# Kernel tuning notes

Measured on AMD Instinct MI355X. Metric: run time of the kernel, lower is better.

## Reference

```python
"""Hybrid diffusion / flow-matching backbone over latent tokens: DEPTH post-norm (DeepNorm) layers,
each a single adaLN-modulated mixer sub-layer whose mixing width is split into four parallel head
groups that all read the same modulated input through ONE combined input projection:
  A: grouped-query attention, per-head RMS-normalised q/k, 2-D axial rotary, swept in 128-query blocks
  B: differential attention (two softmax maps, learned lambda, per-head RMSNorm), 2-D axial rotary
  C: 2-D neighbourhood attention (8x16 clamped window, gathered per grid row, learned relative bias)
  D: bidirectional S5 diagonal complex state-space layer (ZOH, associative scan) + GELU + GLU
Every group output is multiplied by its own SiLU gate path, the groups are concatenated and sent
through ONE output projection. Context tokens are an un-noised prefix processed by the same weights:
context reads only context; latent queries read latent keys plus all context keys in one softmax;
the latent S5 scans start from the final context states of the matching direction.

Inputs:  x (BATCH, SEQ, D_MODEL), c (BATCH, D_MODEL), ctx (BATCH, CTX_LEN, D_MODEL), c_ctx (D_MODEL,),
         per-layer parameters stacked on a leading DEPTH axis.
Output:  latent stream (BATCH, SEQ, D_MODEL).
"""
import math
import jax, jax.numpy as jnp
from jax import lax
import numpy as np

D_MODEL = 1024
BATCH = 4
SEQ = 4096
DEPTH = 4

GRID_W = 64
CTX_LEN = 256
HEAD_DIM = 64
A_HEADS = 4
A_KV_HEADS = 2
B_HEADS = 4
B_QK_DIM = HEAD_DIM // 2
C_HEADS = 4
NA_KH = 8
NA_KW = 16
S5_GROUPS = 16
S5_GROUP_CH = 16
S5_STATE = 64
S5_DT_MIN = 1e-3
S5_DT_MAX = 1e-1

A_WIDTH = A_HEADS * HEAD_DIM
A_KV_WIDTH = A_KV_HEADS * HEAD_DIM
B_WIDTH = B_HEADS * HEAD_DIM
C_WIDTH = C_HEADS * HEAD_DIM
S5_WIDTH = S5_GROUPS * S5_GROUP_CH
MIX_WIDTH = A_WIDTH + B_WIDTH + C_WIDTH + S5_WIDTH
IN_SIZES = (A_WIDTH, A_KV_WIDTH, A_KV_WIDTH, A_WIDTH,
            B_WIDTH, B_WIDTH, B_WIDTH, B_WIDTH,
            C_WIDTH, C_WIDTH, C_WIDTH, C_WIDTH,
            S5_WIDTH, S5_WIDTH)
IN_WIDTH = sum(IN_SIZES)
IN_SPLITS = tuple(int(s) for s in np.cumsum(IN_SIZES)[:-1])

Q_BLOCK = 128
ROPE_BASE = 10000.0
RMS_EPS = 1e-6
LN_EPS = 1e-5
DEEPNORM_ALPHA = (2 * DEPTH) ** 0.25
DEEPNORM_BETA = (8 * DEPTH) ** -0.25


def rms_norm(x, g):
    xf = x.astype(jnp.float32)
    y = xf * lax.rsqrt(jnp.mean(xf * xf, axis=-1, keepdims=True) + RMS_EPS)
    return (y * g).astype(x.dtype)


def layer_norm(x, g, b):
    xf = x.astype(jnp.float32)
    mu = jnp.mean(xf, axis=-1, keepdims=True)
    var = jnp.mean(jnp.square(xf - mu), axis=-1, keepdims=True)
    return ((xf - mu) * lax.rsqrt(var + LN_EPS) * g + b).astype(x.dtype)


def softmax32(s):
    return jax.nn.softmax(s.astype(jnp.float32), axis=-1)


def rope_1d(x, pos):
    half = x.shape[-1] // 2
    inv = ROPE_BASE ** (-jnp.arange(half, dtype=jnp.float32) / half)
    ang = pos.astype(jnp.float32)[:, None] * inv
    cos, sin = jnp.cos(ang).astype(x.dtype), jnp.sin(ang).astype(x.dtype)
    x1, x2 = x[..., :half], x[..., half:]
    return jnp.concatenate([x1 * cos - x2 * sin, x1 * sin + x2 * cos], axis=-1)


def rope_2d(x, row, col):
    h = x.shape[-1] // 2
    return jnp.concatenate([rope_1d(x[..., :h], row), rope_1d(x[..., h:], col)], axis=-1)


def split_heads(t, n):
    b, s, _ = t.shape
    return t.reshape(b, s, n, -1).transpose(0, 2, 1, 3)


def merge_heads(t):
    b, n, s, d = t.shape
    return t.transpose(0, 2, 1, 3).reshape(b, s, n * d)


def sweep_query_blocks(fn, qs):
    def to_blocks(q):
        qb = q.reshape(q.shape[:-2] + (q.shape[-2] // Q_BLOCK, Q_BLOCK, q.shape[-1]))
        return jnp.moveaxis(qb, -3, 0)
    out = lax.map(fn, tuple(to_blocks(q) for q in qs))
    out = jnp.moveaxis(out, 0, -3)
    return out.reshape(out.shape[:-3] + (-1, out.shape[-1]))


def attend(q, k, v, scale):
    p = softmax32(jnp.einsum('bkrqd,bktd->bkrqt', q, k) * scale).astype(v.dtype)
    return jnp.einsum('bkrqt,bktd->bkrqd', p, v)


def gqa_mixer(q_l, k_l, v_l, q_c, k_c, v_c, qn_g, kn_g, row, col, need_ctx):
    rep = A_HEADS // A_KV_HEADS
    scale = HEAD_DIM ** -0.5
    q = rope_2d(rms_norm(split_heads(q_l, A_HEADS), qn_g), row, col)
    k = rope_2d(rms_norm(split_heads(k_l, A_KV_HEADS), kn_g), row, col)
    v = split_heads(v_l, A_KV_HEADS)
    kc = rms_norm(split_heads(k_c, A_KV_HEADS), kn_g)
    vc = split_heads(v_c, A_KV_HEADS)
    k_all = jnp.concatenate([k, kc], axis=2)
    v_all = jnp.concatenate([v, vc], axis=2)

    def group(t):
        b, _, s, d = t.shape
        return t.reshape(b, A_KV_HEADS, rep, s, d)

    def ungroup(o):
        return o.reshape(o.shape[0], A_HEADS, o.shape[3], o.shape[4])

    o = sweep_query_blocks(lambda qs: attend(qs[0], k_all, v_all, scale), (group(q),))
    y_lat = merge_heads(ungroup(o))
    y_ctx = None
    if need_ctx:
        qc = group(rms_norm(split_heads(q_c, A_HEADS), qn_g))
        y_ctx = merge_heads(ungroup(attend(qc, kc, vc, scale)))
    return y_lat, y_ctx


def diff_attend(q1, q2, k1, k2, v, lam, scale):
    p1 = softmax32(jnp.einsum('bhqd,bhtd->bhqt', q1, k1) * scale)
    p2 = softmax32(jnp.einsum('bhqd,bhtd->bhqt', q2, k2) * scale)
    return jnp.einsum('bhqt,bhtd->bhqd', (p1 - lam * p2).astype(v.dtype), v)


def diff_mixer(q_l, k_l, v_l, q_c, k_c, v_c, lq1, lk1, lq2, lk2, subln_g, lam_init, row, col, need_ctx):
    scale = B_QK_DIM ** -0.5
    f32 = jnp.float32
    q = split_heads(q_l, B_HEADS)
    k = split_heads(k_l, B_HEADS)
    v = split_heads(v_l, B_HEADS)
    q1, q2 = rope_2d(q[..., :B_QK_DIM], row, col), rope_2d(q[..., B_QK_DIM:], row, col)
    k1, k2 = rope_2d(k[..., :B_QK_DIM], row, col), rope_2d(k[..., B_QK_DIM:], row, col)
    qc = split_heads(q_c, B_HEADS)
    kc = split_heads(k_c, B_HEADS)
    vc = split_heads(v_c, B_HEADS)
    kc1, kc2 = kc[..., :B_QK_DIM], kc[..., B_QK_DIM:]
    k1_all = jnp.concatenate([k1, kc1], axis=2)
    k2_all = jnp.concatenate([k2, kc2], axis=2)
    v_all = jnp.concatenate([v, vc], axis=2)
    lam = (jnp.exp(jnp.sum(lq1.astype(f32) * lk1.astype(f32)))
           - jnp.exp(jnp.sum(lq2.astype(f32) * lk2.astype(f32))) + lam_init)

    def post(o):
        return merge_heads(rms_norm(o, subln_g) * (1.0 - lam_init))

    o = sweep_query_blocks(
        lambda qs: diff_attend(qs[0], qs[1], k1_all, k2_all, v_all, lam, scale), (q1, q2))
    y_lat = post(o)
    y_ctx = None
    if need_ctx:
        y_ctx = post(diff_attend(qc[..., :B_QK_DIM], qc[..., B_QK_DIM:], kc1, kc2, vc, lam, scale))
    return y_lat, y_ctx


def na_mixer(q_l, k_l, v_l, q_c, k_c, v_c, rpb, need_ctx):
    bsz, seq, _ = q_l.shape
    rows = seq // GRID_W
    kh = min(NA_KH, rows)
    scale = HEAD_DIM ** -0.5
    q = split_heads(q_l, C_HEADS)
    k = split_heads(k_l, C_HEADS)
    v = split_heads(v_l, C_HEADS)
    kc = split_heads(k_c, C_HEADS)
    vc = split_heads(v_c, C_HEADS)

    def grid(t):
        return t.reshape(t.shape[0], t.shape[1], rows, GRID_W, t.shape[-1])

    qg, kg, vg = grid(q), grid(k), grid(v)
    wcol = jnp.arange(GRID_W)
    col_start = jnp.clip(wcol - NA_KW // 2, 0, GRID_W - NA_KW)
    col_idx = col_start[:, None] + jnp.arange(NA_KW)[None, :]
    dc_idx = col_idx - wcol[:, None] + (NA_KW - 1)

    def row_fn(args):
        r, q_row = args
        rs = jnp.clip(r - kh // 2, 0, rows - kh)
        k_win = lax.dynamic_slice_in_dim(kg, rs, kh, axis=2)[:, :, :, col_idx]
        v_win = lax.dynamic_slice_in_dim(vg, rs, kh, axis=2)[:, :, :, col_idx]
        dr_idx = rs + jnp.arange(kh) - r + (NA_KH - 1)
        bias = rpb[:, dr_idx[None, :, None], dc_idx[:, None, :]]
        s_win = jnp.einsum('bhwd,bhiwjd->bhwij', q_row, k_win) * scale + bias
        s_ctx = jnp.einsum('bhwd,bhtd->bhwt', q_row, kc) * scale
        b_, h_, w_ = s_win.shape[:3]
        p = softmax32(jnp.concatenate([s_win.reshape(b_, h_, w_, kh * NA_KW), s_ctx], axis=-1)).astype(v.dtype)
        p_win = p[..., :kh * NA_KW].reshape(b_, h_, w_, kh, NA_KW)
        p_ctx = p[..., kh * NA_KW:]
        return (jnp.einsum('bhwij,bhiwjd->bhwd', p_win, v_win)
                + jnp.einsum('bhwt,bhtd->bhwd', p_ctx, vc))

    out = lax.map(row_fn, (jnp.arange(rows), jnp.moveaxis(qg, 2, 0)))
    out = jnp.moveaxis(out, 0, 2).reshape(q.shape)
    y_lat = merge_heads(out)
    y_ctx = None
    if need_ctx:
        y_ctx = merge_heads(attend(split_heads(q_c, C_HEADS)[:, :, None], kc, vc, scale)[:, :, 0])
    return y_lat, y_ctx


def s5_discretise(a_re, a_im, log_dt, b_re, b_im):
    f32 = jnp.float32
    lam = lax.complex(a_re.astype(f32), a_im.astype(f32))
    dt = jnp.exp(log_dt.astype(f32))[:, None]
    lam_bar = jnp.exp(lam * dt)
    b = lax.complex(b_re.astype(f32), b_im.astype(f32))
    b_bar = ((lam_bar - 1.0) / lam)[..., None] * b
    return lam_bar, b_bar


def _ssm_combine(e1, e2):
    a1, b1 = e1
    a2, b2 = e2
    return a1 * a2, a2 * b1 + b2


def s5_scan(u, lam_bar, b_bar, h0, reverse):
    bu = jnp.einsum('gpc,blgc->blgp', b_bar, u.astype(jnp.complex64))
    if reverse:
        bu = jnp.flip(bu, axis=1)
    if h0 is not None:
        bu = bu.at[:, 0].add(lam_bar * h0)
    a = jnp.broadcast_to(lam_bar, bu.shape)
    _, h = lax.associative_scan(_ssm_combine, (a, bu), axis=1)
    h_last = h[:, -1]
    if reverse:
        h = jnp.flip(h, axis=1)
    return h, h_last


def s5_mixer(u_l, u_c, a_re, a_im, log_dt, b_re, b_im, c_re, c_im, d_skip, w_glu, need_ctx):
    f32 = jnp.float32

    def to_groups(u):
        return u.reshape(u.shape[0], u.shape[1], S5_GROUPS, S5_GROUP_CH)

    ug, ucg = to_groups(u_l), to_groups(u_c)
    disc_f = s5_discretise(a_re[0], a_im[0], log_dt[0], b_re[0], b_im[0])
    disc_b = s5_discretise(a_re[1], a_im[1], log_dt[1], b_re[1], b_im[1])
    c_f = lax.complex(c_re[0].astype(f32), c_im[0].astype(f32))
    c_b = lax.complex(c_re[1].astype(f32), c_im[1].astype(f32))

    def readout(h_f, h_b, u):
        y = (jnp.einsum('gcp,blgp->blgc', c_f, h_f).real
             + jnp.einsum('gcp,blgp->blgc', c_b, h_b).real)
        y = y.reshape(u.shape).astype(u.dtype) + d_skip * u
        z = jax.nn.gelu(y) @ w_glu
        z_val, z_gate = jnp.split(z, 2, axis=-1)
        return z_val * jax.nn.sigmoid(z_gate)

    hc_f, hf_last = s5_scan(ucg, disc_f[0], disc_f[1], None, False)
    hc_b, hb_last = s5_scan(ucg, disc_b[0], disc_b[1], None, True)
    hl_f, _ = s5_scan(ug, disc_f[0], disc_f[1], hf_last, False)
    hl_b, _ = s5_scan(ug, disc_b[0], disc_b[1], hb_last, True)
    y_lat = readout(hl_f, hl_b, u_l)
    y_ctx = readout(hc_f, hc_b, u_c) if need_ctx else None
    return y_lat, y_ctx


def hybrid_layer(x, ctx, c, c_ctx, row, col, layer_idx, need_ctx,
                 w_ada, b_ada, w_in, w_out, ln_g, ln_b, qn_g, kn_g,
                 lq1, lk1, lq2, lk2, subln_g, rpb,
                 a_re, a_im, log_dt, b_re, b_im, c_re, c_im, d_skip, w_glu):
    silu = jax.nn.silu
    shift, scale, gate = jnp.split(silu(c) @ w_ada + b_ada, 3, axis=-1)
    shift_c, scale_c, gate_c = jnp.split(silu(c_ctx) @ w_ada + b_ada, 3, axis=-1)
    h = x * (1.0 + scale[:, None]) + shift[:, None]
    hc = ctx * (1.0 + scale_c) + shift_c
    (aq, ak, av, ag, bq, bk, bv, bg, cq, ck, cv, cg, du, dg) = jnp.split(h @ w_in, IN_SPLITS, axis=-1)
    (aqc, akc, avc, agc, bqc, bkc, bvc, bgc, cqc, ckc, cvc, cgc, duc, dgc) = jnp.split(
        hc @ w_in, IN_SPLITS, axis=-1)
    lam_init = 0.8 - 0.6 * math.exp(-0.3 * layer_idx)

    ya, ya_c = gqa_mixer(aq, ak, av, aqc, akc, avc, qn_g, kn_g, row, col, need_ctx)
    yb, yb_c = diff_mixer(bq, bk, bv, bqc, bkc, bvc, lq1, lk1, lq2, lk2, subln_g, lam_init, row, col, need_ctx)
    yc, yc_c = na_mixer(cq, ck, cv, cqc, ckc, cvc, rpb, need_ctx)
    yd, yd_c = s5_mixer(du, duc, a_re, a_im, log_dt, b_re, b_im, c_re, c_im, d_skip, w_glu, need_ctx)

    y = jnp.concatenate([ya * silu(ag), yb * silu(bg), yc * silu(cg), yd * silu(dg)], axis=-1) @ w_out
    x_new = layer_norm(DEEPNORM_ALPHA * x + gate[:, None] * y, ln_g, ln_b)
    ctx_new = None
    if need_ctx:
        y_c = jnp.concatenate([ya_c * silu(agc), yb_c * silu(bgc), yc_c * silu(cgc), yd_c * silu(dgc)],
                              axis=-1) @ w_out
        ctx_new = layer_norm(DEEPNORM_ALPHA * ctx + gate_c * y_c, ln_g, ln_b)
    return x_new, ctx_new


def setup_inputs(seed: int = 0) -> dict:
    key = jax.random.key(seed)
    ks = jax.random.split(key, 27)
    f32 = jnp.float32

    def nrm(k, shape, s):
        return s * jax.random.normal(k, shape, f32)

    G, P, CH = S5_GROUPS, S5_STATE, S5_GROUP_CH
    return {
        "x": nrm(ks[0], (BATCH, SEQ, D_MODEL), 1.0),
        "c": nrm(ks[1], (BATCH, D_MODEL), 1.0),
        "ctx": nrm(ks[2], (BATCH, CTX_LEN, D_MODEL), 1.0),
        "c_ctx": nrm(ks[3], (D_MODEL,), 1.0),
        "w_ada": nrm(ks[4], (DEPTH, D_MODEL, 3 * D_MODEL), 0.5 * D_MODEL ** -0.5),
        "b_ada": nrm(ks[5], (DEPTH, 3 * D_MODEL), 0.01),
        "w_in": nrm(ks[6], (DEPTH, D_MODEL, IN_WIDTH), D_MODEL ** -0.5),
        "w_out": nrm(ks[7], (DEPTH, MIX_WIDTH, D_MODEL), DEEPNORM_BETA * MIX_WIDTH ** -0.5),
        "ln_g": 1.0 + nrm(ks[8], (DEPTH, D_MODEL), 0.01),
        "ln_b": nrm(ks[9], (DEPTH, D_MODEL), 0.01),
        "qn_g": 1.0 + nrm(ks[10], (DEPTH, HEAD_DIM), 0.01),
        "kn_g": 1.0 + nrm(ks[11], (DEPTH, HEAD_DIM), 0.01),
        "lam_q1": nrm(ks[12], (DEPTH, B_QK_DIM), 0.1),
        "lam_k1": nrm(ks[13], (DEPTH, B_QK_DIM), 0.1),
        "lam_q2": nrm(ks[14], (DEPTH, B_QK_DIM), 0.1),
        "lam_k2": nrm(ks[15], (DEPTH, B_QK_DIM), 0.1),
        "subln_g": 1.0 + nrm(ks[16], (DEPTH, HEAD_DIM), 0.01),
        "na_rpb": nrm(ks[17], (DEPTH, C_HEADS, 2 * NA_KH - 1, 2 * NA_KW - 1), 0.02),
        "s5_a_re": -0.5 + nrm(ks[18], (DEPTH, 2, G, P), 0.01),
        "s5_a_im": math.pi * jnp.arange(P, dtype=f32) + nrm(ks[19], (DEPTH, 2, G, P), 0.01),
        "s5_log_dt": jax.random.uniform(ks[20], (DEPTH, 2, G), f32,
                                        math.log(S5_DT_MIN), math.log(S5_DT_MAX)),
        "s5_b_re": nrm(ks[21], (DEPTH, 2, G, P, CH), (2 * CH) ** -0.5),
        "s5_b_im": nrm(ks[22], (DEPTH, 2, G, P, CH), (2 * CH) ** -0.5),
        "s5_c_re": nrm(ks[23], (DEPTH, 2, G, CH, P), (2 * P) ** -0.5),
        "s5_c_im": nrm(ks[24], (DEPTH, 2, G, CH, P), (2 * P) ** -0.5),
        "s5_d": nrm(ks[25], (DEPTH, S5_WIDTH), 0.5),
        "w_glu": nrm(ks[26], (DEPTH, S5_WIDTH, 2 * S5_WIDTH), S5_WIDTH ** -0.5),
    }


def reference(x, c, ctx, c_ctx, w_ada, b_ada, w_in, w_out, ln_g, ln_b, qn_g, kn_g,
              lam_q1, lam_k1, lam_q2, lam_k2, subln_g, na_rpb,
              s5_a_re, s5_a_im, s5_log_dt, s5_b_re, s5_b_im, s5_c_re, s5_c_im, s5_d, w_glu):
    seq = x.shape[1]
    t = jnp.arange(seq, dtype=jnp.int32)
    row, col = t // GRID_W, t % GRID_W
    for l in range(DEPTH):
        x, ctx = hybrid_layer(
            x, ctx, c, c_ctx, row, col, l, l < DEPTH - 1,
            w_ada[l], b_ada[l], w_in[l], w_out[l], ln_g[l], ln_b[l], qn_g[l], kn_g[l],
            lam_q1[l], lam_k1[l], lam_q2[l], lam_k2[l], subln_g[l], na_rpb[l],
            s5_a_re[l], s5_a_im[l], s5_log_dt[l], s5_b_re[l], s5_b_im[l], s5_c_re[l], s5_c_im[l],
            s5_d[l], w_glu[l])
    return x
```

## Files before the change

kernel.hip:

```cpp
#include <hip/hip_runtime.h>
#include <hip/hip_cooperative_groups.h>
#include <cstdint>
#include <cstdio>
#include <math.h>
namespace cg = cooperative_groups;

constexpr int D = 1024, NB = 4, S = 4096, NL = 4, GW = 64, CT = 256;
constexpr int T = S + CT;
constexpr int MT = NB * T;
constexpr int NP = 3328;
constexpr int AQ = 0, AK = 256, AV = 384, AG = 512, BQ = 768, BK = 1024, BV = 1280, BG = 1536, CQ = 1792, CK = 2048, CV = 2304, CG = 2560, DU = 2816, DG = 3072;
constexpr float RMS_EPS = 1e-6f, LN_EPS = 1e-5f;
constexpr float ALPHA = 1.681792830507429f;
constexpr float LOG2E = 1.4426950408889634f;
constexpr float C2A = 0.125f * LOG2E;
constexpr float C2B = 0.17677669529663687f * LOG2E;
constexpr int NCH = T / 64;
constexpr int NWAVES = 8, NTHR = 512;

typedef unsigned short bf16_t;
typedef float f32x4 __attribute__((ext_vector_type(4)));
typedef unsigned u32x4 __attribute__((ext_vector_type(4)));
typedef unsigned u32x2 __attribute__((ext_vector_type(2)));
#define LAS __attribute__((address_space(3)))
__device__ __forceinline__ float bf2f(bf16_t v) { return __uint_as_float(((unsigned)v) << 16); }
__device__ __forceinline__ unsigned f2bf_u(float f) { unsigned u = __float_as_uint(f); return (u + 0x7fffu + ((u >> 16) & 1u)) >> 16; }
__device__ __forceinline__ bf16_t f2bf(float f) { return (bf16_t)f2bf_u(f); }
__device__ __forceinline__ unsigned pk2(float lo, float hi) { return f2bf_u(lo) | (f2bf_u(hi) << 16); }
__device__ __forceinline__ float silu_f(float v) { return v / (1.f + __expf(-v)); }
__device__ __forceinline__ float sigm_f(float v) { return 1.f / (1.f + __expf(-v)); }
__device__ __forceinline__ float gelu_tanh(float v) { return 0.5f * v * (1.f + tanhf(0.7978845608028654f * (v + 0.044715f * v * v * v))); }

__device__ __forceinline__ int opaque_v(int x) { asm volatile("" : "+v"(x)); return x; }
__device__ __forceinline__ int opaque_s(int x) { asm volatile("" : "+s"(x)); return x; }
struct Params {
    const float *x, *c, *ctx, *c_ctx, *w_ada, *b_ada, *w_in, *w_out, *ln_g, *ln_b, *qn_g, *kn_g, *lq1, *lk1, *lq2, *lk2, *subln_g, *rpb;
    const float *a_re, *a_im, *log_dt, *b_re, *b_im, *c_re, *c_im, *s5_d, *w_glu;
    float* xl;
    float* xc;
    float* mod;
    float* tabA;
    float* tabB;
    bf16_t* Win_t;
    bf16_t* Wout_t;
    bf16_t* Wglu_t;
    bf16_t* A;
    bf16_t* P;
    bf16_t* ys5;
    float* Sbuf;
    bf16_t* Hinb;
    bf16_t* Ttab; bf16_t* Etab; bf16_t* Ftab; float* apow; float* lampow;
    unsigned* ctl;
    float* disc;
    float* lamv;
};
struct KArgs { const float* in[27]; float* out; unsigned char* ws; };
constexpr size_t al256(size_t x) { return (x + 255) & ~(size_t)255; }
constexpr size_t O_CTL = 0, O_XC = O_CTL + (1 << 20), O_MOD = O_XC + al256((size_t)NB * CT * D * 4), O_TABA = O_MOD + al256((size_t)NL * 5 * 3 * D * 4), O_TABB = O_TABA + 8192,
    O_WIN = O_TABB + 4096, O_WOUT = O_WIN + al256((size_t)NL * NP * D * 2), O_WGLU = O_WOUT + al256((size_t)NL * D * D * 2), O_A = O_WGLU + al256((size_t)NL * 512 * 256 * 2),
    O_P = O_A + al256((size_t)MT * D * 2), O_YS5 = O_P + al256((size_t)MT * NP * 2), O_SBUF = O_YS5 + al256((size_t)MT * 256 * 2), O_HINB = O_SBUF + al256((size_t)NB * 16 * 272 * 256 * 4), O_TTAB = O_HINB + al256((size_t)NB * 16 * 272 * 256 * 2),
    O_ETAB = O_TTAB + al256((size_t)NL * 16 * 31 * 256 * 2), O_FTAB = O_ETAB + al256((size_t)NL * 16 * 2 * 128 * 256 * 2), O_LAM16 = O_FTAB + al256((size_t)NL * 16 * 2 * 256 * 128 * 2),
    O_LAMPOW = O_LAM16 + al256((size_t)NL * 2 * 16 * 64 * 32 * 4), O_SMALL = O_LAMPOW + al256((size_t)NL * 2 * 16 * 64 * 34 * 4);
constexpr int SM_N[18] = {NL * D, NL * D, NL * 64, NL * 64, NL * 32, NL * 32, NL * 32, NL * 32, NL * 64, NL * 4 * 15 * 31, NL * 2 * 16 * 64, NL * 2 * 16 * 64, NL * 2 * 16, NL * 2 * 16 * 64 * 16, NL * 2 * 16 * 64 * 16, NL * 2 * 16 * 16 * 64, NL * 2 * 16 * 16 * 64, NL * 256};
constexpr int sm_off(int i) { int o = 0; for (int k = 0; k < i; ++k) o += (SM_N[k] + 63) & ~63; return o; }
constexpr size_t O_DISC = O_SMALL + al256((size_t)sm_off(18) * 4);
constexpr size_t O_LAMV = O_DISC + al256((size_t)NL * 2 * 16 * 64 * 34 * 4);
constexpr size_t O_END = O_LAMV + 256;
template <class Tp> __device__ __forceinline__ Tp* opaque_p(Tp* x) { asm volatile("" : "+s"(x)); return x; }
__device__ __forceinline__ Params make_params(const KArgs& ka, bool prologue) {
    Params p;
    const float** f = (const float**)&p;
    if (prologue) { for (int i = 0; i < 27; ++i) f[i] = ka.in[i]; }
    else {
        for (int i = 0; i < 27; ++i) f[i] = nullptr;
        const float* sm = (const float*)(opaque_p(ka.ws) + O_SMALL);
        p.ln_g = sm + sm_off(0); p.ln_b = sm + sm_off(1); p.qn_g = sm + sm_off(2); p.kn_g = sm + sm_off(3); p.lq1 = sm + sm_off(4); p.lk1 = sm + sm_off(5); p.lq2 = sm + sm_off(6); p.lk2 = sm + sm_off(7);
        p.subln_g = sm + sm_off(8); p.rpb = sm + sm_off(9); p.a_re = sm + sm_off(10); p.a_im = sm + sm_off(11); p.log_dt = sm + sm_off(12); p.b_re = sm + sm_off(13); p.b_im = sm + sm_off(14);
        p.c_re = sm + sm_off(15); p.c_im = sm + sm_off(16); p.s5_d = sm + sm_off(17);
    }
    unsigned char* ws = opaque_p(ka.ws);
    p.xl = opaque_p(ka.out); p.xc = (float*)(ws + O_XC); p.mod = (float*)(ws + O_MOD); p.tabA = (float*)(ws + O_TABA); p.tabB = (float*)(ws + O_TABB);
    p.Win_t = (bf16_t*)(ws + O_WIN); p.Wout_t = (bf16_t*)(ws + O_WOUT); p.Wglu_t = (bf16_t*)(ws + O_WGLU); p.A = (bf16_t*)(ws + O_A); p.P = (bf16_t*)(ws + O_P);
    p.ys5 = (bf16_t*)(ws + O_YS5); p.Sbuf = (float*)(ws + O_SBUF); p.Hinb = (bf16_t*)(ws + O_HINB); p.Ttab = (bf16_t*)(ws + O_TTAB); p.Etab = (bf16_t*)(ws + O_ETAB); p.Ftab = (bf16_t*)(ws + O_FTAB); p.apow = (float*)(ws + O_LAM16); p.lampow = (float*)(ws + O_LAMPOW); p.ctl = (unsigned*)(ws + O_CTL); p.disc = (float*)(ws + O_DISC); p.lamv = (float*)(ws + O_LAMV);
    return p;
}
__device__ __forceinline__ float* xrow(const Params& p, int m) { const int b = m / T, t = m - b * T; return t < S ? p.xl + ((size_t)b * S + t) * D : p.xc + ((size_t)b * CT + (t - S)) * D; }
__device__ __forceinline__ int modrow(int m) { const int b = m / T, t = m - b * T; return t < S ? b : 4; }
namespace pg8 {
#define PG8_LAS __attribute__((address_space(3)))
typedef unsigned short bf16_t;
typedef short bf16x8 __attribute__((ext_vector_type(8)));
typedef float f32x4 __attribute__((ext_vector_type(4)));
typedef unsigned u32x4 __attribute__((ext_vector_type(4)));
constexpr int BM = 256, BK = 64, HALF = 128, HTB = HALF * BK * 2  , STAGE_BYTES = 8 * HTB, NXCD = 8, WGM = 8;

__host__ __device__ __forceinline__ int lds_byte(int r, int c) { const int st = (r >> 4) * 2 + (c >> 5), rr = r & 15, cc = c & 31, ob = rr * 64 + cc * 2; return st * 1024 + (ob ^ (((ob >> 9) & 1) << 5)); }
__host__ __device__ __forceinline__ void stage_rc(int b, int& R, int& C) { const int st = b / 1024, sb = b % 1024, swz = sb ^ (((sb >> 9) & 1) << 5); R = (st >> 1) * 16 + swz / 64; C = (st & 1) * 32 + (swz % 64) / 2; }
__host__ __device__ __forceinline__ int perm32(int rho) { const int n = rho >> 4, i = rho & 15; return 8 * (i >> 2) + 4 * n + (i & 3); }

struct Unit { int pm, pn; };
struct Gemm { const bf16_t* A; const bf16_t* Bt; int M, N, K; };

struct StaticOrder {
    int nM, nN, nwg, G, c;
    __host__ __device__ void init(int M, int N, int G_, int c_) { nM = M / BM; nN = N / BM; nwg = nM * nN; G = G_; c = c_; }
    __host__ __device__ bool next(int i, Unit& u) const {
        const long L = (long)i * G + c; if (L >= nwg) return false;
        int wgid = (int)L; { const int q = nwg / NXCD, r = nwg % NXCD, xcd = wgid % NXCD, off = wgid / NXCD; wgid = (xcd < r ? xcd * (q + 1) : r * (q + 1) + (xcd - r) * q) + off; }
        const int nig = WGM * nN, gid = wgid / nig, fm = gid * WGM, gsz = (nM - fm) < WGM ? (nM - fm) : WGM;
        u.pm = fm + ((wgid % nig) % gsz); u.pn = (wgid % nig) / gsz; return true;
    }
    __device__ __forceinline__ void a_ready(const Unit&) const {}
    __device__ __forceinline__ void done(const Unit&) const {}
};

__device__ __forceinline__ unsigned cvt_pk_bf16(float lo, float hi) { unsigned r; asm volatile("v_cvt_pk_bf16_f32 %0, %1, %2" : "=v"(r) : "v"(lo), "v"(hi)); return r; }
typedef float f32x2 __attribute__((ext_vector_type(2)));
template <class Epi, class Sched, bool ALIGN_EPI = false, bool SP2 = false>
__device__ __forceinline__ void gemm_phase(PG8_LAS unsigned char* lds, const Gemm g, const Sched& S, const Epi& E, int tid_in) {
    const int tid = tid_in, wid = __builtin_amdgcn_readfirstlane(tid >> 6), lane = tid & 63, wr = wid >> 2, wc = wid & 3, fr = lane & 15, fq = lane >> 4;
    const int K = g.K, nt = K / BK;
    unsigned voffA[2], voffB[2];
#pragma unroll
    for (int i = 0; i < 2; ++i) { int R, C; stage_rc(tid * 16 + i * 8192, R, C); const int Rb = Epi::PERM ? ((R & ~31) + perm32(R & 31)) : R;
        voffA[i] = (unsigned)(R * K + C) * 2u; voffB[i] = (unsigned)(Rb * K + C) * 2u; }
    const size_t kstep = (size_t)(BK * 2);
    const size_t hstep = (size_t)HALF * K * 2;
    const size_t tstep = 2 * hstep;
    const unsigned ldsw = (unsigned)wid * 1024u;
    const int aoff = lds_byte(wr * 64 + fr, fq * 8), boff = lds_byte(wc * 32 + fr, fq * 8);
#define PG8_SA(b, h) (((b) * 2 + (h)) * HTB)
#define PG8_SB(b, h) ((4 + (b) * 2 + (h)) * HTB)
#define PG8_STAGE(bufoff, gbase, voff) do { _Pragma("unroll") for (int _i = 0; _i < 2; ++_i) \
        __builtin_amdgcn_global_load_lds((const unsigned*)((const char*)(gbase) + (voff)[_i]), (PG8_LAS unsigned*)(lds + (bufoff) + ldsw + _i * 8192), 16, 0, 0); } while (0)
#define PG8_LDA(dst, b, h) do { _Pragma("unroll") for (int m = 0; m < 4; ++m) _Pragma("unroll") for (int k = 0; k < 2; ++k) dst[m][k] = *(const PG8_LAS bf16x8*)(lds + PG8_SA(b, h) + aoff + m * 2048 + k * 1024); } while (0)
#define PG8_LDB(dst, b, h) do { _Pragma("unroll") for (int n = 0; n < 2; ++n) _Pragma("unroll") for (int k = 0; k < 2; ++k) dst[n][k] = *(const PG8_LAS bf16x8*)(lds + PG8_SB(b, h) + boff + n * 2048 + k * 1024); } while (0)
#define PG8_MMA(ai, bj, At, Bt) do { __builtin_amdgcn_s_setprio(1); _Pragma("unroll") for (int m = 0; m < 4; ++m) _Pragma("unroll") for (int n = 0; n < 2; ++n) _Pragma("unroll") for (int k = 0; k < 2; ++k) \
        acc[ai][bj][m][n] = __builtin_amdgcn_mfma_f32_16x16x32_bf16(Bt[n][k], At[m][k], acc[ai][bj][m][n], 0, 0, 0); __builtin_amdgcn_s_setprio(0); } while (0)
#define PG8_WAIT_V(n) asm volatile("s_waitcnt vmcnt(" #n ")" ::: "memory")
#define PG8_WAIT_L(n) asm volatile("s_waitcnt lgkmcnt(" #n ")" ::: "memory")
#define PG8_BAR __builtin_amdgcn_s_barrier()
#define PG8_SCHED __builtin_amdgcn_sched_barrier(0)
    Unit cur, nxt; int ui = 0;
    if (!S.next(0, cur)) return;
    f32x4 acc[2][2][4][2];
#pragma unroll
    for (int a = 0; a < 2; ++a)
#pragma unroll
        for (int b = 0; b < 2; ++b)
#pragma unroll
            for (int m = 0; m < 4; ++m)
#pragma unroll
                for (int n = 0; n < 2; ++n) acc[a][b][m][n] = (f32x4){0.f, 0.f, 0.f, 0.f};
    bf16x8 At[4][2], B0[2][2], B1[2][2];
    const char* cA = (const char*)g.A + (size_t)cur.pm * tstep; const char* cB = (const char*)g.Bt + (size_t)cur.pn * tstep;
    S.a_ready(cur);
    if constexpr (SP2) {
        PG8_STAGE(PG8_SB(0, 0), cB, voffB); PG8_STAGE(PG8_SB(0, 1), cB + hstep, voffB); PG8_STAGE(PG8_SA(0, 0), cA, voffA); PG8_STAGE(PG8_SA(0, 1), cA + hstep, voffA);
        if (wr == 1) PG8_BAR;
        PG8_WAIT_V(2); PG8_BAR;
        PG8_STAGE(PG8_SB(1, 0), cB + kstep, voffB); PG8_STAGE(PG8_SA(1, 0), cA + kstep, voffA); PG8_STAGE(PG8_SB(1, 1), cB + hstep + kstep, voffB);
        PG8_WAIT_V(6); PG8_BAR;
    } else {
        PG8_STAGE(PG8_SB(0, 0), cB, voffB); PG8_STAGE(PG8_SA(0, 0), cA, voffA); PG8_STAGE(PG8_SB(0, 1), cB + hstep, voffB); PG8_STAGE(PG8_SA(0, 1), cA + hstep, voffA);
        if (wr == 1) PG8_BAR;
        PG8_WAIT_V(4); PG8_BAR;
        PG8_STAGE(PG8_SB(1, 0), cB + kstep, voffB); PG8_STAGE(PG8_SA(1, 0), cA + kstep, voffA); PG8_STAGE(PG8_SB(1, 1), cB + hstep + kstep, voffB);
        PG8_WAIT_V(6); PG8_BAR;
    }
    for (;;) {
        const bool has_next = S.next(ui + 1, nxt);
        const char* nA = has_next ? (const char*)g.A + (size_t)nxt.pm * tstep : cA; const char* nB = has_next ? (const char*)g.Bt + (size_t)nxt.pn * tstep : cB;
        for (int t = 0; t < nt; t += 2) {
            const bool last = (t == nt - 2);
            const char* a1 = cA + (size_t)(t + 1) * kstep;
            const char* a2 = last ? nA : cA + (size_t)(t + 2) * kstep; const char* b2 = last ? nB : cB + (size_t)(t + 2) * kstep;
            const char* a3 = a2 + kstep; const char* b3 = b2 + kstep;
            if (last && has_next) S.a_ready(nxt);
            if constexpr (SP2) {
            PG8_LDB(B0, 0, 0); PG8_LDB(B1, 0, 1); PG8_SCHED; PG8_LDA(At, 0, 0); PG8_STAGE(PG8_SA(1, 1), a1 + hstep, voffA);
            PG8_WAIT_V(8); PG8_WAIT_L(0); PG8_BAR; PG8_MMA(0, 0, At, B0); PG8_MMA(0, 1, At, B1); PG8_BAR; PG8_SCHED;
            PG8_LDA(At, 0, 1); PG8_STAGE(PG8_SB(0, 0), b2, voffB); PG8_STAGE(PG8_SB(0, 1), b2 + hstep, voffB); PG8_STAGE(PG8_SA(0, 0), a2, voffA);
            PG8_WAIT_V(8); PG8_WAIT_L(0); PG8_BAR; PG8_MMA(1, 0, At, B0); PG8_MMA(1, 1, At, B1); PG8_BAR; PG8_SCHED;
            PG8_LDB(B0, 1, 0); PG8_LDB(B1, 1, 1); PG8_SCHED; PG8_LDA(At, 1, 0); PG8_STAGE(PG8_SA(0, 1), a2 + hstep, voffA);
            PG8_WAIT_V(8); PG8_WAIT_L(0); PG8_BAR; PG8_MMA(0, 0, At, B0); PG8_MMA(0, 1, At, B1); PG8_BAR; PG8_SCHED;
            PG8_LDA(At, 1, 1); PG8_STAGE(PG8_SB(1, 0), b3, voffB); PG8_STAGE(PG8_SB(1, 1), b3 + hstep, voffB); PG8_STAGE(PG8_SA(1, 0), a3, voffA);
            PG8_WAIT_V(8); PG8_WAIT_L(0); PG8_BAR; PG8_MMA(1, 0, At, B0); PG8_MMA(1, 1, At, B1); PG8_BAR; PG8_SCHED;
            } else {
            PG8_LDB(B0, 0, 0); PG8_SCHED; PG8_LDA(At, 0, 0); PG8_STAGE(PG8_SA(1, 1), a1 + hstep, voffA);
            PG8_WAIT_L(8); PG8_BAR; PG8_WAIT_L(0); PG8_MMA(0, 0, At, B0); PG8_BAR; PG8_SCHED;
            PG8_LDB(B1, 0, 1); PG8_STAGE(PG8_SB(0, 0), b2, voffB);
            PG8_BAR; PG8_WAIT_L(0); PG8_MMA(0, 1, At, B1); PG8_BAR;
            PG8_LDA(At, 0, 1); PG8_STAGE(PG8_SA(0, 0), a2, voffA);
            PG8_BAR; PG8_WAIT_L(0); PG8_MMA(1, 0, At, B0); PG8_BAR; PG8_SCHED;
            PG8_STAGE(PG8_SB(0, 1), b2 + hstep, voffB);
            PG8_WAIT_V(6); PG8_BAR; PG8_MMA(1, 1, At, B1); PG8_BAR;
            PG8_LDB(B0, 1, 0); PG8_SCHED; PG8_LDA(At, 1, 0); PG8_STAGE(PG8_SA(0, 1), a2 + hstep, voffA);
            PG8_WAIT_L(8); PG8_BAR; PG8_WAIT_L(0); PG8_MMA(0, 0, At, B0); PG8_BAR; PG8_SCHED;
            PG8_LDB(B1, 1, 1); PG8_STAGE(PG8_SB(1, 0), b3, voffB);
            PG8_BAR; PG8_WAIT_L(0); PG8_MMA(0, 1, At, B1); PG8_BAR;
            PG8_LDA(At, 1, 1); PG8_STAGE(PG8_SA(1, 0), a3, voffA);
            PG8_BAR; PG8_WAIT_L(0); PG8_MMA(1, 0, At, B0); PG8_BAR; PG8_SCHED;
            PG8_STAGE(PG8_SB(1, 1), b3 + hstep, voffB);
            PG8_WAIT_V(6); PG8_BAR; PG8_MMA(1, 1, At, B1); PG8_BAR;
            }
        }
        if constexpr (ALIGN_EPI) { if (wr == 0) PG8_BAR; }
        if constexpr (!Epi::AFTER_DRAIN) { E(acc, cur, wr, wc, fr, fq); S.done(cur); }
        if (!has_next) break;
#pragma unroll
        for (int a = 0; a < 2; ++a)
#pragma unroll
            for (int b = 0; b < 2; ++b)
#pragma unroll
                for (int m = 0; m < 4; ++m)
#pragma unroll
                    for (int n = 0; n < 2; ++n) acc[a][b][m][n] = (f32x4){0.f, 0.f, 0.f, 0.f};
        cur = nxt; cA = nA; cB = nB; ++ui;
        if constexpr (ALIGN_EPI) { if (wr == 1) PG8_BAR; }
    }
    PG8_WAIT_V(0);
    if constexpr (!ALIGN_EPI) { if (wr == 0) PG8_BAR; }
    PG8_BAR;
    if constexpr (Epi::AFTER_DRAIN) { E.fused(acc, cur, wr, wc, fr, fq, lds, wid, lane); S.done(cur); }
#undef PG8_SA
#undef PG8_SB
#undef PG8_STAGE
#undef PG8_LDA
#undef PG8_LDB
#undef PG8_MMA
#undef PG8_WAIT_V
#undef PG8_WAIT_L
#undef PG8_BAR
#undef PG8_SCHED
}
}
namespace pg8 {
struct EpiInProj {
    static constexpr bool PERM = true, AFTER_DRAIN = false;
    ::bf16_t* P; const float* tabA; const float* tabB; const float* qn_g; const float* kn_g;
    __device__ __forceinline__ void operator()(const f32x4 (&acc)[2][2][4][2], const Unit& u, int wr_, int wc_, int fr_, int fq_) const {
        const int fr = opaque_v(fr_), fq = opaque_v(fq_), wr = opaque_s(wr_), wc = opaque_s(wc_);
        const int pn = u.pn, m0 = u.pm * BM; const int t0 = m0 % T; const bool lat = t0 < S;
        int type = 0; float qs = 1.f; const float* g = nullptr;
        if (pn == 0) { type = 3; qs = C2A; g = qn_g; }
        else if (pn == 1) { if (wc < 2) { type = 3; g = kn_g; } }
        else if (pn == 2 || pn == 6 || pn == 10 || pn == 12) type = 1;
        else if (pn == 3) { type = 4; qs = C2B; }
        else if (pn == 4) type = 4;
        else if (pn == 7) { type = 2; qs = C2A; }
        ::bf16_t* base = P + (size_t)(m0 + wr * 64 + fr) * NP + 256 * pn + 64 * wc + 8 * fq;
        f32x4 gv[2][2];
        if (type == 3) {
#pragma unroll
            for (int bj = 0; bj < 2; ++bj)
#pragma unroll
                for (int n = 0; n < 2; ++n) gv[bj][n] = *(const f32x4*)(g + 32 * bj + 16 * n + 4 * fq);
        }
#pragma unroll
        for (int ai = 0; ai < 2; ++ai) {
            const int prow = (t0 >> 6) + 2 * ai + wr;
#pragma unroll
            for (int m = 0; m < 4; ++m) {
                f32x4 v[2][2];
#pragma unroll
                for (int bj = 0; bj < 2; ++bj)
#pragma unroll
                    for (int n = 0; n < 2; ++n) v[bj][n] = acc[ai][bj][m][n];
                const int pcol = 16 * m + fr;
                if (type == 1) {
#pragma unroll
                    for (int bj = 0; bj < 2; ++bj)
#pragma unroll
                        for (int n = 0; n < 2; ++n)
#pragma unroll
                            for (int e = 0; e < 4; ++e) v[bj][n][e] = silu_f(v[bj][n][e]);
                } else if (type == 2) {
#pragma unroll
                    for (int bj = 0; bj < 2; ++bj)
#pragma unroll
                        for (int n = 0; n < 2; ++n) v[bj][n] = v[bj][n] * qs;
                } else if (type == 3) {
                    float ss = 0.f;
#pragma unroll
                    for (int bj = 0; bj < 2; ++bj)
#pragma unroll
                        for (int n = 0; n < 2; ++n) ss += (v[bj][n][0] * v[bj][n][0] + v[bj][n][1] * v[bj][n][1]) + (v[bj][n][2] * v[bj][n][2] + v[bj][n][3] * v[bj][n][3]);
                    ss += __shfl_xor(ss, 16); ss += __shfl_xor(ss, 32);
                    const float rs = rsqrtf(ss * (1.f / 64.f) + RMS_EPS);
#pragma unroll
                    for (int bj = 0; bj < 2; ++bj)
#pragma unroll
                        for (int n = 0; n < 2; ++n) v[bj][n] = v[bj][n] * rs * gv[bj][n];
                    if (lat) {
#pragma unroll
                        for (int bj = 0; bj < 2; ++bj) {
                            const int pos = bj == 0 ? prow : pcol;
                            const f32x4 t0v = *(const f32x4*)(tabA + (pos * 16 + 4 * fq) * 2), t1v = *(const f32x4*)(tabA + (pos * 16 + 4 * fq) * 2 + 4);
                            const float cs[4] = {t0v[0], t0v[2], t1v[0], t1v[2]}, sn[4] = {t0v[1], t0v[3], t1v[1], t1v[3]};
#pragma unroll
                            for (int e = 0; e < 4; ++e) { const float x1 = v[bj][0][e], x2 = v[bj][1][e]; v[bj][0][e] = x1 * cs[e] - x2 * sn[e]; v[bj][1][e] = x1 * sn[e] + x2 * cs[e]; }
                        }
                    }
                    if (qs != 1.f) {
#pragma unroll
                        for (int bj = 0; bj < 2; ++bj)
#pragma unroll
                            for (int n = 0; n < 2; ++n) v[bj][n] = v[bj][n] * qs;
                    }
                } else if (type == 4) {
                    if (lat) {
                        const int pos = (fq >> 1) == 0 ? prow : pcol;
                        const f32x4 t0v = *(const f32x4*)(tabB + (pos * 8 + 4 * (fq & 1)) * 2), t1v = *(const f32x4*)(tabB + (pos * 8 + 4 * (fq & 1)) * 2 + 4);
                        const float cs[4] = {t0v[0], t0v[2], t1v[0], t1v[2]}, sn[4] = {t0v[1], t0v[3], t1v[1], t1v[3]};
#pragma unroll
                        for (int bj = 0; bj < 2; ++bj)
#pragma unroll
                            for (int e = 0; e < 4; ++e) { const float x1 = v[bj][0][e], x2 = v[bj][1][e]; v[bj][0][e] = x1 * cs[e] - x2 * sn[e]; v[bj][1][e] = x1 * sn[e] + x2 * cs[e]; }
                    }
                    if (qs != 1.f) {
#pragma unroll
                        for (int bj = 0; bj < 2; ++bj)
#pragma unroll
                            for (int n = 0; n < 2; ++n) v[bj][n] = v[bj][n] * qs;
                    }
                }
                ::bf16_t* rowp = base + (size_t)(ai * HALF + m * 16) * NP;
#pragma unroll
                for (int bj = 0; bj < 2; ++bj) {
                    u32x4 w; w.x = cvt_pk_bf16(v[bj][0][0], v[bj][0][1]); w.y = cvt_pk_bf16(v[bj][0][2], v[bj][0][3]); w.z = cvt_pk_bf16(v[bj][1][0], v[bj][1][1]); w.w = cvt_pk_bf16(v[bj][1][2], v[bj][1][3]);
                    *(u32x4*)(rowp + 32 * bj) = w;
                }
            }
        }
    }
};
struct EpiOutProj {
    static constexpr bool PERM = false, AFTER_DRAIN = false;
    float* xl; float* xc; const float* mod_l;
    __device__ __forceinline__ void operator()(const f32x4 (&acc)[2][2][4][2], const Unit& u, int wr_, int wc_, int fr_, int fq_) const {
        const int fr = opaque_v(fr_), fq = opaque_v(fq_), wr = opaque_s(wr_), wc = opaque_s(wc_);
        const int m0 = u.pm * BM; const int b = m0 / T, t0 = m0 - b * T;
        float* xb = t0 < S ? xl + ((size_t)b * S + t0) * D : xc + ((size_t)b * CT + (t0 - S)) * D;
        const float* gate = mod_l + (size_t)(t0 < S ? b : 4) * 3 * D + 2 * D;
        const int col0 = u.pn * BM + wc * 32 + 4 * fq;
        f32x4 gv[2][2];
#pragma unroll
        for (int bj = 0; bj < 2; ++bj)
#pragma unroll
            for (int n = 0; n < 2; ++n) gv[bj][n] = *(const f32x4*)(gate + col0 + bj * HALF + n * 16);
#pragma unroll
        for (int ai = 0; ai < 2; ++ai)
#pragma unroll
            for (int m = 0; m < 4; ++m) {
                float* xr = xb + (size_t)(ai * HALF + wr * 64 + m * 16 + fr) * D + col0;
#pragma unroll
                for (int bj = 0; bj < 2; ++bj)
#pragma unroll
                    for (int n = 0; n < 2; ++n) { const f32x4 xv = *(const f32x4*)(xr + bj * HALF + n * 16); *(f32x4*)(xr + bj * HALF + n * 16) = xv * ALPHA + gv[bj][n] * acc[ai][bj][m][n]; }
            }
    }
};
struct EpiGlu {
    static constexpr bool PERM = true, AFTER_DRAIN = false;
    ::bf16_t* Y; const ::bf16_t* P;
    __device__ __forceinline__ void operator()(const f32x4 (&acc)[2][2][4][2], const Unit& u, int wr_, int wc_, int fr_, int fq_) const {
        const int fr = opaque_v(fr_), fq = opaque_v(fq_), wr = opaque_s(wr_), wc = opaque_s(wc_);
        const int m0 = u.pm * BM, col8 = 128 * u.pn + 32 * wc + 8 * fq;
#pragma unroll
        for (int ai = 0; ai < 2; ++ai)
#pragma unroll
            for (int m = 0; m < 4; ++m) {
                const size_t row = (size_t)(m0 + ai * HALF + wr * 64 + m * 16 + fr);
                const u32x4 gt = *(const u32x4*)(P + row * NP + DG + col8);
                float o[8];
#pragma unroll
                for (int n = 0; n < 2; ++n)
#pragma unroll
                    for (int e = 0; e < 4; ++e) { const float v = acc[ai][0][m][n][e], g = acc[ai][1][m][n][e]; o[4 * n + e] = v * sigm_f(g); }
                u32x4 w;
#pragma unroll
                for (int e = 0; e < 4; ++e) { const float ga = __uint_as_float(gt[e] << 16), gb = __uint_as_float(gt[e] & 0xffff0000u); w[e] = cvt_pk_bf16(o[2 * e] * ga, o[2 * e + 1] * gb); }
                *(u32x4*)(Y + row * D + 768 + col8) = w;
            }
    }
};
}
__device__ __forceinline__ float wave_sum(float v) {
#pragma unroll
    for (int o = 1; o < 64; o <<= 1) v += __shfl_xor(v, o);
    return v;
}
__device__ __forceinline__ void transpose_item(const float* W, int K, int N, bf16_t* WT, int kb, int nphys0, int lbase, int pt, LAS float* scr, int lane) {
    const int k0 = 64 * kb;
#pragma unroll 8
    for (int i = 0; i < 32; ++i) { const int kk = 2 * i + (lane >> 5); scr[kk * 33 + (lane & 31)] = W[(size_t)(k0 + kk) * N + lbase + (lane & 31)]; }
    asm volatile("s_waitcnt lgkmcnt(0)" ::: "memory");
    const int c = lane & 7;
#pragma unroll
    for (int j = 0; j < 4; ++j) {
        const int n = (lane >> 3) + 8 * j; const int fq = n >> 3, nn = (n >> 2) & 1, e = n & 3;
        const int lo = pt == 0 ? n : pt == 1 ? 16 * nn + 4 * fq + e : 16 * (fq >> 1) + 8 * nn + 4 * (fq & 1) + e;
        const LAS float* s = scr + (8 * c) * 33 + lo;
        u32x4 o; o.x = pk2(s[0 * 33], s[1 * 33]); o.y = pk2(s[2 * 33], s[3 * 33]); o.z = pk2(s[4 * 33], s[5 * 33]); o.w = pk2(s[6 * 33], s[7 * 33]);
        *(u32x4*)(WT + (size_t)(nphys0 + n) * K + k0 + 8 * c) = o;
    }
    asm volatile("s_waitcnt lgkmcnt(0)" ::: "memory");
}
__device__ __forceinline__ void phase_prologue(const Params& p, const KArgs& ka, LAS unsigned char* lds, int gw, int ngw, int wave, int lane) {
    {
        float* sm = (float*)(ka.ws + O_SMALL);
#pragma unroll
        for (int i = 0; i < 18; ++i) { const float* src = ka.in[8 + i]; float* dst = sm + sm_off(i); for (int e = gw * 64 + lane; e < SM_N[i]; e += ngw * 64) dst[e] = src[e]; }
    }
    LAS float* sc5 = (LAS float*)lds;
    LAS float* scr = (LAS float*)(lds + 20480 + wave * 9216);
    for (int i = threadIdx.x; i < 5 * D; i += NTHR) { const float v = i < 4 * D ? p.c[i] : p.c_ctx[i - 4 * D]; sc5[i] = v / (1.f + expf(-v)); }
    __syncthreads();
    for (int it = gw; it < NL * 48; it += ngw) {
        const int l = it / 48, j = (it % 48) * 64 + lane;
        const float* w = p.w_ada + (size_t)l * D * 3 * D + j;
        float a0 = 0.f, a1 = 0.f, a2 = 0.f, a3 = 0.f, a4 = 0.f;
#pragma unroll 8
        for (int k = 0; k < D; ++k) { const float wv = w[(size_t)k * 3 * D]; a0 += sc5[k] * wv; a1 += sc5[D + k] * wv; a2 += sc5[2 * D + k] * wv; a3 += sc5[3 * D + k] * wv; a4 += sc5[4 * D + k] * wv; }
        const float bb = p.b_ada[l * 3 * D + j]; float* o = p.mod + (size_t)l * 5 * 3 * D + j;
        o[0] = a0 + bb; o[3 * D] = a1 + bb; o[6 * D] = a2 + bb; o[9 * D] = a3 + bb; o[12 * D] = a4 + bb;
    }
    if (gw == 0 && lane < NL) {
        float d1 = 0.f, d2 = 0.f;
        for (int i = 0; i < 32; ++i) { d1 += p.lq1[lane * 32 + i] * p.lk1[lane * 32 + i]; d2 += p.lq2[lane * 32 + i] * p.lk2[lane * 32 + i]; }
        p.lamv[lane] = expf(d1) - expf(d2) + (0.8f - 0.6f * expf(-0.3f * (float)lane));
    }
    for (int i = gw * 64 + lane; i < 64 * 16 + 64 * 8; i += ngw * 64) {
        if (i < 1024) { const int pos = i >> 4, k = i & 15; const float an = (float)pos * powf(10000.f, -(float)k / 16.f); p.tabA[2 * i] = cosf(an); p.tabA[2 * i + 1] = sinf(an); }
        else { const int j = i - 1024, pos = j >> 3, k = j & 7; const float an = (float)pos * powf(10000.f, -(float)k / 8.f); p.tabB[2 * j] = cosf(an); p.tabB[2 * j + 1] = sinf(an); }
    }
    constexpr int I_IN = 16 * 104, I_OUT = 16 * 32, I_GLU = 4 * 16, I_L = I_IN + I_OUT + I_GLU;
    for (int it = gw; it < NL * I_L; it += ngw) {
        const int l = it / I_L; int r = it % I_L;
        if (r < I_IN) {
            const int kb = r / 104, nb = r % 104, c = 32 * nb, pn = c >> 8, bj = (c >> 7) & 1, wc = (c >> 5) & 3;
            const int pt = (pn == 0 || (pn == 1 && wc < 2)) ? 1 : (pn == 3 || pn == 4) ? 2 : 0;
            transpose_item(p.w_in + (size_t)l * D * NP, D, NP, p.Win_t + (size_t)l * NP * D, kb, c, 256 * pn + 64 * wc + 32 * bj, pt, scr, lane);
        } else if ((r -= I_IN) < I_OUT) {
            const int kb = r / 32, nb = r % 32;
            transpose_item(p.w_out + (size_t)l * D * D, D, D, p.Wout_t + (size_t)l * D * D, kb, 32 * nb, 32 * nb, 0, scr, lane);
        } else {
            r -= I_OUT; const int kb = r / 16, nb = r % 16, c = 32 * nb, pn = c >> 8, bj = (c >> 7) & 1, wc = (c >> 5) & 3;
            transpose_item(p.w_glu + (size_t)l * 256 * 512, 256, 512, p.Wglu_t + (size_t)l * 512 * 256, kb, c, 256 * bj + 128 * pn + 32 * wc, 0, scr, lane);
        }
    }
}
__device__ __forceinline__ void phase_rows(const Params& p, int l_prev, int l_next, int gw, int ngw, int lane) {
    for (int m = gw; m < MT; m += ngw) {
        const int b = m / T, t = m - b * T; const bool lat = t < S;
        if (l_next == NL && !lat) continue;
        float* xr = lat ? p.xl + ((size_t)b * S + t) * D : p.xc + ((size_t)b * CT + (t - S)) * D;
        f32x4 v[4];
        if (l_prev < 0) {
            const float* src = lat ? p.x + ((size_t)b * S + t) * D : p.ctx + ((size_t)b * CT + (t - S)) * D;
#pragma unroll
            for (int j = 0; j < 4; ++j) { v[j] = *(const f32x4*)(src + 4 * lane + 256 * j); *(f32x4*)(xr + 4 * lane + 256 * j) = v[j]; }
        } else {
            float s = 0.f;
#pragma unroll
            for (int j = 0; j < 4; ++j) { v[j] = *(const f32x4*)(xr + 4 * lane + 256 * j); s += (v[j][0] + v[j][1]) + (v[j][2] + v[j][3]); }
            const float mean = wave_sum(s) * (1.f / D); float q = 0.f;
#pragma unroll
            for (int j = 0; j < 4; ++j) { v[j] = v[j] - mean; q += (v[j][0] * v[j][0] + v[j][1] * v[j][1]) + (v[j][2] * v[j][2] + v[j][3] * v[j][3]); }
            const float rstd = rsqrtf(wave_sum(q) * (1.f / D) + LN_EPS);
#pragma unroll
            for (int j = 0; j < 4; ++j) {
                const f32x4 g = *(const f32x4*)(p.ln_g + l_prev * D + 4 * lane + 256 * j), be = *(const f32x4*)(p.ln_b + l_prev * D + 4 * lane + 256 * j);
                v[j] = v[j] * rstd * g + be; *(f32x4*)(xr + 4 * lane + 256 * j) = v[j];
            }
        }
        if (l_next < NL) {
            const float* md = p.mod + ((size_t)l_next * 5 + (lat ? b : 4)) * 3 * D;
            bf16_t* ar = p.A + (size_t)m * D;
#pragma unroll
            for (int j = 0; j < 4; ++j) {
                const f32x4 sh = *(const f32x4*)(md + 4 * lane + 256 * j), sc = *(const f32x4*)(md + D + 4 * lane + 256 * j);
                const f32x4 h = v[j] * (sc + 1.f) + sh;
                u32x2 w; w.x = pk2(h[0], h[1]); w.y = pk2(h[2], h[3]); *(u32x2*)(ar + 4 * lane + 256 * j) = w;
            }
        }
    }
}
namespace att {
typedef short bf16x8 __attribute__((ext_vector_type(8)));
typedef short s16x4 __attribute__((ext_vector_type(4)));
typedef float f32x16 __attribute__((ext_vector_type(16)));
typedef float f32x2_t __attribute__((ext_vector_type(2)));
typedef __bf16 bf16x2_t __attribute__((ext_vector_type(2)));
constexpr int SLOT = 16384, L_RING = 0, L_OST = 49152, L_WSF = L_OST + 8 * 8192, L_RPB = L_WSF + 8 * 256, L_END = L_RPB + 2048;
constexpr float THR = 6.f;
#define ATT_MFMA(a, b, c) __builtin_amdgcn_mfma_f32_32x32x16_bf16(a, b, c, 0, 0, 0)
#define ATT_WAIT_BAR(N) asm volatile("s_waitcnt vmcnt(" #N ") lgkmcnt(0)\n\ts_barrier" ::: "memory")
__device__ __forceinline__ int crow(int r, int hi) { return (r & 3) + 8 * (r >> 2) + 4 * hi; }
__device__ __forceinline__ unsigned cvtpk(float lo, float hi) { f32x2_t v = {lo, hi}; bf16x2_t b = __builtin_convertvector(v, bf16x2_t); return __builtin_bit_cast(unsigned, b); }
__device__ __forceinline__ void glds16(const void* g, unsigned lds_base) {
    unsigned sv; asm volatile("s_mov_b32 %0, m0\n\ts_mov_b32 m0, %2\n\ts_nop 0\n\tglobal_load_lds_dwordx4 %1, off\n\ts_mov_b32 m0, %0" : "=&s"(sv) : "v"(g), "s"(lds_base) : "memory"); }
#define ATT_MX3(a, b, c) __builtin_fmaxf(__builtin_fmaxf((a), (b)), (c))
__device__ __forceinline__ float rowmax(const f32x16& p0, const f32x16& p1) {
    float a = ATT_MX3(p0[0], p0[1], p1[0]), b = ATT_MX3(p0[2], p0[3], p1[1]); a = ATT_MX3(a, p1[2], p1[3]);
#pragma unroll
    for (int r = 4; r < 16; r += 4) { a = ATT_MX3(a, p0[r], p0[r + 1]); b = ATT_MX3(b, p0[r + 2], p0[r + 3]); a = ATT_MX3(a, p1[r], p1[r + 1]); b = ATT_MX3(b, p1[r + 2], p1[r + 3]); }
    float m = __builtin_fmaxf(a, b); auto rr = __builtin_amdgcn_permlane32_swap(__float_as_uint(m), __float_as_uint(m), false, false);
    return __builtin_fmaxf(__uint_as_float(rr[0]), __uint_as_float(rr[1])); }
__device__ __forceinline__ float rowsum(const f32x16& p0, const f32x16& p1) {
    float a = 0.f, b = 0.f;
#pragma unroll
    for (int r = 0; r < 16; r += 2) { a += p0[r] + p1[r]; b += p0[r + 1] + p1[r + 1]; }
    return a + b; }
__device__ __forceinline__ void vfrags(bf16x8 (&vf)[4], int vb, int d0) {
    s16x4 lo[4], hi[4];
    if (d0 == 0) {
#pragma unroll
        for (int ks = 0; ks < 4; ++ks) {
            asm volatile("ds_read_b64_tr_b16 %0,%1 offset:%c2" : "=&v"(lo[ks]) : "v"(vb), "i"(ks * 1024) : "memory");
            asm volatile("ds_read_b64_tr_b16 %0,%1 offset:%c2" : "=&v"(hi[ks]) : "v"(vb), "i"(ks * 1024 + 512) : "memory"); }
    } else {
#pragma unroll
        for (int ks = 0; ks < 4; ++ks) {
            asm volatile("ds_read_b64_tr_b16 %0,%1 offset:%c2" : "=&v"(lo[ks]) : "v"(vb), "i"(4096 + ks * 1024) : "memory");
            asm volatile("ds_read_b64_tr_b16 %0,%1 offset:%c2" : "=&v"(hi[ks]) : "v"(vb), "i"(4096 + ks * 1024 + 512) : "memory"); }
    }
    asm volatile("s_waitcnt lgkmcnt(0)" : "+v"(lo[0]), "+v"(lo[1]), "+v"(lo[2]), "+v"(lo[3]), "+v"(hi[0]), "+v"(hi[1]), "+v"(hi[2]), "+v"(hi[3]) :: "memory");
#pragma unroll
    for (int ks = 0; ks < 4; ++ks) vf[ks] = (bf16x8){lo[ks][0], lo[ks][1], lo[ks][2], lo[ks][3], hi[ks][0], hi[ks][1], hi[ks][2], hi[ks][3]};
}
struct PW { u32x4 w[4]; };
__device__ __forceinline__ void packp(PW& pw, const f32x16& p0, const f32x16& p1) {
#pragma unroll
    for (int i = 0; i < 4; ++i) { pw.w[0][i] = cvtpk(p0[2 * i], p0[2 * i + 1]); pw.w[1][i] = cvtpk(p0[8 + 2 * i], p0[9 + 2 * i]); pw.w[2][i] = cvtpk(p1[2 * i], p1[2 * i + 1]); pw.w[3][i] = cvtpk(p1[8 + 2 * i], p1[9 + 2 * i]); }
}
__device__ __forceinline__ bool softmax_tile(f32x16& p0, f32x16& p1, float& mhat, float& l_reg, float& f, bool first) {
    const float rm = rowmax(p0, p1);
    bool resc = false; f = 1.f;
    if (first || __any(rm > THR)) {
        const float dl = first ? rm : __builtin_fmaxf(rm, 0.f); mhat += dl;
#pragma unroll
        for (int r = 0; r < 16; ++r) { p0[r] -= dl; p1[r] -= dl; }
        if (!first) { f = __builtin_amdgcn_exp2f(-dl); l_reg *= f; resc = true; }
    }
#pragma unroll
    for (int r = 0; r < 16; ++r) { p0[r] = __builtin_amdgcn_exp2f(p0[r]); p1[r] = __builtin_amdgcn_exp2f(p1[r]); }
    l_reg += rowsum(p0, p1);
    return resc;
}
struct UnitDesc { int var, b, h, kvh, qrow0, f0, n0, f1, n1; };
struct LayerConst { int l; float lam, one_m_lam_init; };

template <int VAR> __device__ __forceinline__ void attn_unit(const Params& p, const UnitDesc& u, const LayerConst& lc, LAS unsigned char* lds, int tid_in) {
    const int tid = opaque_v(tid_in), lane = tid & 63, r32 = lane & 31, hi = lane >> 5; const int wid = __builtin_amdgcn_readfirstlane(tid >> 6);
    constexpr int QOFF = VAR == 0 ? AQ : VAR == 1 ? BQ : CQ, KOFF = VAR == 0 ? AK : VAR == 1 ? BK : CK, VOFF = VAR == 0 ? AV : VAR == 1 ? BV : CV, GOFF = VAR == 0 ? AG : VAR == 1 ? BG : CG, YOFF = VAR * 256;
    const size_t rowb = (size_t)u.b * T;
    const unsigned lds0 = (unsigned)(uintptr_t)lds;
    LAS float* wsf = (LAS float*)(lds + L_WSF) + wid * 64;
    LAS float* ost = (LAS float*)(lds + L_OST) + wid * 2048;
    LAS float* rpbL = (LAS float*)(lds + L_RPB);
    const int NT = u.n0 + u.n1;
    const bf16_t* kbase = p.P + (rowb + lane) * NP + KOFF + u.kvh * 64 + wid * 8;
    const bf16_t* vbase = p.P + (rowb + 16 * (wid & 3) + (lane >> 2)) * NP + VOFF + u.kvh * 64 + (wid >> 2) * 32 + (lane & 3) * 8;
#define ATT_TROW(j) (((j) < u.n0 ? u.f0 + (j) : u.f1 + ((j) - u.n0)) * 64)
#define ATT_DMA(j, slot) do { const size_t ro_ = (size_t)ATT_TROW(j) * NP; \
        glds16(kbase + ro_, (unsigned)__builtin_amdgcn_readfirstlane(lds0 + L_RING + (slot) * SLOT + wid * 1024)); \
        glds16(vbase + ro_, (unsigned)__builtin_amdgcn_readfirstlane(lds0 + L_RING + (slot) * SLOT + 8192 + wid * 1024)); } while (0)
    ATT_DMA(0, 0);
    if (NT > 1) ATT_DMA(1, 1);
    if (VAR == 2) { for (int i = tid; i < 15 * 31; i += NTHR) rpbL[i] = p.rpb[((size_t)lc.l * 4 + u.h) * 15 * 31 + i] * LOG2E; }
    const bf16_t* qp = p.P + (rowb + u.qrow0 + wid * 32 + r32) * NP + QOFF + u.h * 64 + hi * 8;
    bf16x8 qr[4];
#pragma unroll
    for (int d0 = 0; d0 < 4; ++d0) qr[d0] = *(const bf16x8*)(qp + d0 * 16);
    const int qt = u.qrow0 + wid * 32 + r32; const int gr = qt >> 6, gwc = qt & 63;
    const int rs0 = min(max(gr - 4, 0), 56), cs0 = min(max(gwc - 8, 0), 48);
    const bool latq = u.qrow0 < S;
    f32x16 o[2], o2[2]; o[0] = f32x16{}; o[1] = f32x16{}; o2[0] = f32x16{}; o2[1] = f32x16{};
    float mhat = 0.f, l_reg = 0.f, mhat2 = 0.f, l_reg2 = 0.f;
    f32x16 negm = f32x16{}, negm2 = f32x16{};
    bool started = false;
    for (int j = 0; j < NT; ++j) {
        if (j + 1 < NT) ATT_WAIT_BAR(2); else ATT_WAIT_BAR(0);
        if (j + 2 < NT) { const int s2 = (j + 2) % 3; ATT_DMA(j + 2, s2); }
        const int sl = (j % 3) * SLOT;
        const int trow = ATT_TROW(j);
        bool active = true; const bool wintile = (VAR == 2) && latq && trow < S;
        if (wintile) { const int kr = trow >> 6; active = (kr >= rs0) && (kr < rs0 + 8); }
        if (!active) continue;
        const LAS unsigned char* kp = lds + L_RING + sl + hi * 1024 + r32 * 16;
        const int vb = (int)(lds0 + L_RING + sl + 8192) + ((lane >> 4) & 1) * 32 + (lane & 3) * 8 + (4 * hi + ((lane & 15) >> 2)) * 64;
        if (VAR != 1) {
            f32x16 p0, p1;
#pragma unroll
            for (int d0 = 0; d0 < 4; ++d0) {
                const bf16x8 b0 = *(const LAS bf16x8*)(kp + d0 * 2048), b1 = *(const LAS bf16x8*)(kp + d0 * 2048 + 512);
                p0 = ATT_MFMA(b0, qr[d0], d0 == 0 ? negm : p0); p1 = ATT_MFMA(b1, qr[d0], d0 == 0 ? negm : p1);
            }
            if (wintile) {
                const int kr = trow >> 6; const LAS float* brow = rpbL + (kr - gr + 7) * 31 + 15 - gwc;
#pragma unroll
                for (int r = 0; r < 16; ++r) {
                    const int kc = crow(r, hi);
                    p0[r] = ((unsigned)(kc - cs0) < 16u) ? p0[r] + brow[kc] : -INFINITY;
                    p1[r] = ((unsigned)(kc + 32 - cs0) < 16u) ? p1[r] + brow[kc + 32] : -INFINITY;
                }
            }
            float f; const bool resc = softmax_tile(p0, p1, mhat, l_reg, f, !started);
            if (resc || !started) {
#pragma unroll
                for (int r = 0; r < 16; ++r) negm[r] = -mhat;
            }
            if (resc) {
                if (hi == 0) wsf[r32] = f;
#pragma unroll
                for (int d_ = 0; d_ < 2; ++d_)
#pragma unroll
                    for (int r = 0; r < 16; ++r) o[d_][r] *= wsf[crow(r, hi)];
            }
            started = true;
            PW pw; packp(pw, p0, p1);
#pragma unroll
            for (int d0 = 0; d0 < 2; ++d0) {
                bf16x8 vf[4]; vfrags(vf, vb, d0);
#pragma unroll
                for (int ks = 0; ks < 4; ++ks) o[d0] = ATT_MFMA(__builtin_bit_cast(bf16x8, pw.w[ks]), vf[ks], o[d0]);
            }
        } else {
            PW pw, pw2; float f = 1.f, f2 = 1.f; bool resc = false;
            {
                f32x16 p0 = f32x16{}, p1 = f32x16{};
#pragma unroll
                for (int d0 = 0; d0 < 2; ++d0) {
                    const bf16x8 b0 = *(const LAS bf16x8*)(kp + d0 * 2048), b1 = *(const LAS bf16x8*)(kp + d0 * 2048 + 512);
                    p0 = ATT_MFMA(b0, qr[d0], p0); p1 = ATT_MFMA(b1, qr[d0], p1);
                }
                const float rm = rowmax(p0, p1);
                if (!started) mhat = rm;
                else if (__any(rm - mhat > THR)) { const float mn = __builtin_fmaxf(mhat, rm); f = __builtin_amdgcn_exp2f(mhat - mn); mhat = mn; l_reg *= f; resc = true; }
#pragma unroll
                for (int r = 0; r < 16; ++r) { p0[r] = __builtin_amdgcn_exp2f(p0[r] - mhat); p1[r] = __builtin_amdgcn_exp2f(p1[r] - mhat); }
                l_reg += rowsum(p0, p1);
                packp(pw, p0, p1);
            }
            {
                f32x16 q0 = f32x16{}, q1 = f32x16{};
#pragma unroll
                for (int d0 = 2; d0 < 4; ++d0) {
                    const bf16x8 b0 = *(const LAS bf16x8*)(kp + d0 * 2048), b1 = *(const LAS bf16x8*)(kp + d0 * 2048 + 512);
                    q0 = ATT_MFMA(b0, qr[d0], q0); q1 = ATT_MFMA(b1, qr[d0], q1);
                }
                const float rm = rowmax(q0, q1);
                if (!started) mhat2 = rm;
                else if (__any(rm - mhat2 > THR)) { const float mn = __builtin_fmaxf(mhat2, rm); f2 = __builtin_amdgcn_exp2f(mhat2 - mn); mhat2 = mn; l_reg2 *= f2; resc = true; }
#pragma unroll
                for (int r = 0; r < 16; ++r) { q0[r] = __builtin_amdgcn_exp2f(q0[r] - mhat2); q1[r] = __builtin_amdgcn_exp2f(q1[r] - mhat2); }
                l_reg2 += rowsum(q0, q1);
                packp(pw2, q0, q1);
            }
            if (resc) {
                if (hi == 0) { wsf[r32] = f; wsf[32 + r32] = f2; }
#pragma unroll
                for (int d_ = 0; d_ < 2; ++d_)
#pragma unroll
                    for (int r = 0; r < 16; ++r) { o[d_][r] *= wsf[crow(r, hi)]; o2[d_][r] *= wsf[32 + crow(r, hi)]; }
            }
            started = true;
#pragma unroll
            for (int d0 = 0; d0 < 2; ++d0) {
                bf16x8 vf[4]; vfrags(vf, vb, d0);
#pragma unroll
                for (int ks = 0; ks < 4; ++ks) { o[d0] = ATT_MFMA(__builtin_bit_cast(bf16x8, pw.w[ks]), vf[ks], o[d0]); o2[d0] = ATT_MFMA(__builtin_bit_cast(bf16x8, pw2.w[ks]), vf[ks], o2[d0]); }
            }
        }
    }
    { auto rr = __builtin_amdgcn_permlane32_swap(__float_as_uint(l_reg), __float_as_uint(l_reg), false, false); l_reg = __uint_as_float(rr[0]) + __uint_as_float(rr[1]); }
    if (VAR == 1) { auto rr = __builtin_amdgcn_permlane32_swap(__float_as_uint(l_reg2), __float_as_uint(l_reg2), false, false); l_reg2 = __uint_as_float(rr[0]) + __uint_as_float(rr[1]); }
    if (hi == 0) { wsf[r32] = 1.f / l_reg; if (VAR == 1) wsf[32 + r32] = lc.lam / l_reg2; }
#pragma unroll
    for (int r = 0; r < 16; ++r) {
        const int orow = crow(r, hi); const float a1 = wsf[orow];
        if (VAR == 1) { const float a2 = wsf[32 + orow]; ost[orow * 64 + r32] = o[0][r] * a1 - o2[0][r] * a2; ost[orow * 64 + 32 + r32] = o[1][r] * a1 - o2[1][r] * a2; }
        else { ost[orow * 64 + r32] = o[0][r] * a1; ost[orow * 64 + 32 + r32] = o[1][r] * a1; }
    }
    asm volatile("s_waitcnt lgkmcnt(0)" ::: "memory");
    const size_t mrow0 = rowb + u.qrow0 + wid * 32;
#pragma unroll
    for (int i = 0; i < 4; ++i) {
        const int row = i * 8 + (lane >> 3), ch = lane & 7;
        const f32x4 x0 = *(const LAS f32x4*)(ost + row * 64 + ch * 8), x1 = *(const LAS f32x4*)(ost + row * 64 + ch * 8 + 4);
        float v[8] = {x0[0], x0[1], x0[2], x0[3], x1[0], x1[1], x1[2], x1[3]};
        if (VAR == 1) {
            float ss = 0.f;
#pragma unroll
            for (int e = 0; e < 8; ++e) ss += v[e] * v[e];
            ss += __shfl_xor(ss, 1); ss += __shfl_xor(ss, 2); ss += __shfl_xor(ss, 4);
            const float rs = rsqrtf(ss * (1.f / 64.f) + RMS_EPS) * lc.one_m_lam_init;
            const f32x4 g0 = *(const f32x4*)(p.subln_g + lc.l * 64 + ch * 8), g1 = *(const f32x4*)(p.subln_g + lc.l * 64 + ch * 8 + 4);
            const float gg[8] = {g0[0], g0[1], g0[2], g0[3], g1[0], g1[1], g1[2], g1[3]};
#pragma unroll
            for (int e = 0; e < 8; ++e) v[e] *= rs * gg[e];
        }
        const u32x4 gt = *(const u32x4*)(p.P + (mrow0 + row) * NP + GOFF + u.h * 64 + ch * 8);
        u32x4 w;
#pragma unroll
        for (int e = 0; e < 4; ++e) { const float ga = __uint_as_float(gt[e] << 16), gb = __uint_as_float(gt[e] & 0xffff0000u); w[e] = cvtpk(v[2 * e] * ga, v[2 * e + 1] * gb); }
        *(u32x4*)(p.A + (mrow0 + row) * D + YOFF + u.h * 64 + ch * 8) = w;
    }
    asm volatile("s_waitcnt lgkmcnt(0)\n\ts_barrier" ::: "memory");
#undef ATT_TROW
#undef ATT_DMA
}

__device__ __forceinline__ LayerConst make_lc(const Params& p, int l) {
    const float lam_init = 0.8f - 0.6f * __expf(-0.3f * (float)l);
    return LayerConst{l, p.lamv[l], 1.f - lam_init};
}
__device__ __forceinline__ void unit_a(const Params& p, const LayerConst& lc, int uidx, LAS unsigned char* lds, int tid_in) {
    UnitDesc u; u.var = 0; u.b = uidx >> 6; u.kvh = (uidx >> 5) & 1; u.h = u.kvh * 2 + ((uidx >> 4) & 1); u.qrow0 = (uidx & 15) * 256; u.f0 = 0; u.n0 = 68; u.f1 = 0; u.n1 = 0; attn_unit<0>(p, u, lc, lds, tid_in); }
__device__ __forceinline__ void unit_b(const Params& p, const LayerConst& lc, int uidx, LAS unsigned char* lds, int tid_in) {
    UnitDesc u; u.var = 1; u.b = uidx >> 6; u.h = (uidx >> 4) & 3; u.kvh = u.h; u.qrow0 = (uidx & 15) * 256; u.f0 = 0; u.n0 = 68; u.f1 = 0; u.n1 = 0; attn_unit<1>(p, u, lc, lds, tid_in); }
__device__ __forceinline__ void unit_c(const Params& p, const LayerConst& lc, int uidx, LAS unsigned char* lds, int tid_in) {
    UnitDesc u; u.var = 2; u.b = uidx >> 6; u.h = (uidx >> 4) & 3; u.kvh = u.h; const int qb = uidx & 15; u.qrow0 = qb * 256;
    const int ra = min(max(4 * qb - 4, 0), 56), rb = min(max(4 * qb + 3 - 4, 0), 56) + 8; u.f0 = 64; u.n0 = 4; u.f1 = ra; u.n1 = rb - ra; attn_unit<2>(p, u, lc, lds, tid_in); }
__device__ __forceinline__ void unit_ctx(const Params& p, const LayerConst& lc, int uidx, LAS unsigned char* lds, int tid_in) {
    const int var = uidx >> 4, b = (uidx >> 2) & 3, h = uidx & 3;
    UnitDesc u; u.var = var; u.b = b; u.h = h; u.kvh = var == 0 ? (h >> 1) : h; u.qrow0 = S; u.f0 = 64; u.n0 = 4; u.f1 = 0; u.n1 = 0;
    if (var == 0) attn_unit<0>(p, u, lc, lds, tid_in); else if (var == 1) attn_unit<1>(p, u, lc, lds, tid_in); else attn_unit<2>(p, u, lc, lds, tid_in);
}
}
namespace s5m {
typedef short bf16x8 __attribute__((ext_vector_type(8)));
constexpr int NCK = T / 16;
constexpr int TT_SZ = 31 * 256, E_SZ = 2 * 128 * 256, F_SZ = 2 * 256 * 128;
#define S5_MFMA(a, b, c) __builtin_amdgcn_mfma_f32_16x16x32_bf16(a, b, c, 0, 0, 0)
__device__ __forceinline__ void build_a(const Params& p, int gw, int ngw, int lane) {
    for (int it = gw * 64 + lane; it < NL * 2 * 16 * 64; it += ngw * 64) {
        const size_t ip = (size_t)it; const int ig = it >> 6;
        float* dsc = p.disc + ip * 34;
        const double ar = p.a_re[ip], ai = p.a_im[ip], dt = exp((double)p.log_dt[ig]);
        const double e = exp(ar * dt), lr = e * cos(ai * dt), li = e * sin(ai * dt);
        const double nr = lr - 1.0, ni = li, den = ar * ar + ai * ai; const double cr = (nr * ar + ni * ai) / den, ci = (ni * ar - nr * ai) / den;
        dsc[0] = (float)lr; dsc[1] = (float)li;
        for (int c = 0; c < 16; ++c) { const double br = p.b_re[ip * 16 + c], bi = p.b_im[ip * 16 + c]; dsc[2 + c] = (float)(cr * br - ci * bi); dsc[18 + c] = (float)(cr * bi + ci * br); }
        double pr = 1.0, pi = 0.0; float* lp = p.lampow + ip * 34;
        for (int k = 0; k <= 16; ++k) { lp[2 * k] = (float)pr; lp[2 * k + 1] = (float)pi; if (k < 16) { const double tr = pr * lr - pi * li, ti = pr * li + pi * lr; pr = tr; pi = ti; } }
        const double a_r = pr, a_i = pi; double qr = pr, qi = pi; float* ap = p.apow + ip * 32;
        for (int j = 1; j <= 16; ++j) { ap[2 * (j - 1)] = (float)qr; ap[2 * (j - 1) + 1] = (float)qi; const double tr = qr * a_r - qi * a_i, ti = qr * a_i + qi * a_r; qr = tr; qi = ti; }
    }
}
__device__ __forceinline__ void build_b(const Params& p, int gw, int ngw, int lane) {
    constexpr int NE = NL * 16 * 2 * 128 * 32;
    for (int it = gw * 64 + lane; it < NE; it += ngw * 64) {
        {
            const int half = it & 1, s = (it >> 1) & 15, row = (it >> 5) & 127, dir = (it >> 12) & 1, lg = it >> 13, g = lg & 15, l = lg >> 4;
            const int part = row & 1, st = row >> 1; const size_t ip = (size_t)((l * 2 + dir) * 16 + g) * 64 + st;
            const int k = dir == 0 ? 15 - s : s; const float wr = p.lampow[ip * 34 + 2 * k], wi = p.lampow[ip * 34 + 2 * k + 1];
            float v[8];
#pragma unroll
            for (int c = 0; c < 8; ++c) { const float br = p.disc[ip * 34 + 2 + half * 8 + c], bi = p.disc[ip * 34 + 18 + half * 8 + c]; v[c] = part == 0 ? wr * br - wi * bi : wr * bi + wi * br; }
            u32x4 o; o.x = pk2(v[0], v[1]); o.y = pk2(v[2], v[3]); o.z = pk2(v[4], v[5]); o.w = pk2(v[6], v[7]);
            *(u32x4*)(p.Etab + (size_t)it * 8) = o;
        }
        {
            const int k8 = it & 15, row = (it >> 4) & 255, dir = (it >> 12) & 1, lg = it >> 13, g = lg & 15, l = lg >> 4;
            const int st0 = k8 * 4, t = row >> 4, c = row & 15; const size_t ig = (size_t)((l * 2 + dir) * 16 + g);
            const int k = dir == 0 ? t + 1 : 16 - t;
            float v[8];
#pragma unroll
            for (int j = 0; j < 4; ++j) {
                const size_t ip = ig * 64 + st0 + j; const float wr = p.lampow[ip * 34 + 2 * k], wi = p.lampow[ip * 34 + 2 * k + 1];
                const float cr = p.c_re[(ig * 16 + c) * 64 + st0 + j], ci = p.c_im[(ig * 16 + c) * 64 + st0 + j];
                v[2 * j] = cr * wr - ci * wi; v[2 * j + 1] = -(cr * wi + ci * wr);
            }
            u32x4 o; o.x = pk2(v[0], v[1]); o.y = pk2(v[2], v[3]); o.z = pk2(v[4], v[5]); o.w = pk2(v[6], v[7]);
            *(u32x4*)(p.Ftab + (size_t)it * 8) = o;
        }
    }
    for (int it = gw * 64 + lane; it < NL * 16 * 256; it += ngw * 64) {
        const int cc = it & 15, c = (it >> 4) & 15, lg = it >> 8, g = lg & 15, l = lg >> 4;
        float kf[16], kb[16];
#pragma unroll
        for (int t = 0; t < 16; ++t) { kf[t] = 0.f; kb[t] = 0.f; }
#pragma unroll
        for (int dir = 0; dir < 2; ++dir) {
            const size_t ig = (size_t)((l * 2 + dir) * 16 + g);
            const float* cre = p.c_re + (ig * 16 + c) * 64; const float* cim = p.c_im + (ig * 16 + c) * 64;
            for (int st = 0; st < 64; ++st) {
                const size_t ip = ig * 64 + st;
                const float lr = p.disc[ip * 34], li = p.disc[ip * 34 + 1], br = p.disc[ip * 34 + 2 + cc], bi = p.disc[ip * 34 + 18 + cc];
                float wr = cre[st] * br - cim[st] * bi, wi = cre[st] * bi + cim[st] * br;
#pragma unroll
                for (int t = 0; t < 16; ++t) { if (dir == 0) kf[t] += wr; else kb[t] += wr; const float nr = wr * lr - wi * li, ni = wr * li + wi * lr; wr = nr; wi = ni; }
            }
        }
        bf16_t* o = p.Ttab + (size_t)lg * TT_SZ + c * 16 + cc;
#pragma unroll
        for (int t = 1; t < 16; ++t) { o[(15 + t) * 256] = f2bf(kf[t]); o[(15 - t) * 256] = f2bf(kb[t]); }
        o[15 * 256] = f2bf(kf[0] + kb[0]);
    }
}
constexpr int L_HIN = 0, L_UT = NCK * 512, L_S5END = L_UT + 2 * 8192;
template <int CTRL> __device__ __forceinline__ float dppf(float x) { return __int_as_float(__builtin_amdgcn_update_dpp(0, __float_as_int(x), CTRL, 0xf, 0xf, true)); }
template <int CTRL> __device__ __forceinline__ void hs_stage(f32x4& X, float a0r, float a0i, float a1r, float a1i) {
    const float y0 = dppf<CTRL>(X[0]), y1 = dppf<CTRL>(X[1]), y2 = dppf<CTRL>(X[2]), y3 = dppf<CTRL>(X[3]);
    X[0] += a0r * y0 - a0i * y1; X[1] += a0r * y1 + a0i * y0; X[2] += a1r * y2 - a1i * y3; X[3] += a1r * y3 + a1i * y2;
}
template <int DIR> __device__ __forceinline__ void scan_tile(f32x4& X, f32x4& Cin, const float (&a1)[2][2], const float (&apos)[2][2], int lane, int nn) {
    constexpr int B = DIR == 0 ? 0x110 : 0x100;
    float p0r = a1[0][0], p0i = a1[0][1], p1r = a1[1][0], p1i = a1[1][1];
    hs_stage<B + 1>(X, p0r, p0i, p1r, p1i);
    { const float t0 = p0r * p0r - p0i * p0i, t1 = 2.f * p0r * p0i, t2 = p1r * p1r - p1i * p1i, t3 = 2.f * p1r * p1i; p0r = t0; p0i = t1; p1r = t2; p1i = t3; }
    hs_stage<B + 2>(X, p0r, p0i, p1r, p1i);
    { const float t0 = p0r * p0r - p0i * p0i, t1 = 2.f * p0r * p0i, t2 = p1r * p1r - p1i * p1i, t3 = 2.f * p1r * p1i; p0r = t0; p0i = t1; p1r = t2; p1i = t3; }
    hs_stage<B + 4>(X, p0r, p0i, p1r, p1i);
    { const float t0 = p0r * p0r - p0i * p0i, t1 = 2.f * p0r * p0i, t2 = p1r * p1r - p1i * p1i, t3 = 2.f * p1r * p1i; p0r = t0; p0i = t1; p1r = t2; p1i = t3; }
    hs_stage<B + 8>(X, p0r, p0i, p1r, p1i);
    f32x4 Tt;
    Tt[0] = X[0] + apos[0][0] * Cin[0] - apos[0][1] * Cin[1]; Tt[1] = X[1] + apos[0][0] * Cin[1] + apos[0][1] * Cin[0];
    Tt[2] = X[2] + apos[1][0] * Cin[2] - apos[1][1] * Cin[3]; Tt[3] = X[3] + apos[1][0] * Cin[3] + apos[1][1] * Cin[2];
    f32x4 Ex; const bool first = DIR == 0 ? nn == 0 : nn == 15;
#pragma unroll
    for (int i = 0; i < 4; ++i) { const float sh = dppf<B + 1>(Tt[i]); Ex[i] = first ? Cin[i] : sh; }
    const int src = DIR == 0 ? ((lane & 48) | 15) : (lane & 48);
#pragma unroll
    for (int i = 0; i < 4; ++i) Cin[i] = __shfl(Tt[i], src);
    X = Ex;
}
__device__ __forceinline__ void unit(const Params& p, int l, int b, int g, LAS unsigned char* lds, int tid_in) {
    const int tid = opaque_v(tid_in), lane = tid & 63, wave = __builtin_amdgcn_readfirstlane(tid >> 6), nn = lane & 15, kg = lane >> 4;
    const size_t rowb = (size_t)b * T;
    LAS unsigned char* HIN = lds + L_HIN; LAS unsigned char* UT = lds + L_UT;
    const int sj = tid >> 5, sq = tid & 31;
    const bf16_t* usrc = p.P + (rowb + sj * 16 + (sq >> 1)) * NP + DU + g * 16 + (sq & 1) * 8;
    const int udst = sj * 512 + ((sq ^ sj) * 16);
#define S5_ULOAD(cb) (*(const u32x4*)(usrc + (size_t)(cb) * 256 * NP))
#define S5_UWRITE(cb, r) (*(LAS u32x4*)(UT + ((cb) & 1) * 8192 + udst) = (r))
#define S5_UFRAG(cb, kb) (*(const LAS bf16x8*)(UT + ((cb) & 1) * 8192 + nn * 512 + ((((2 * (kb) + (kg >> 1)) * 2 + (kg & 1)) ^ nn) * 16)))
    const int kbase = 32 * wave + 4 * kg;
#define S5_SHADDR(cb, rb) (HIN + ((cb) * 16 + nn) * 512 + ((((kbase + 16 * (rb)) >> 3) ^ nn) * 16) + ((kbase + 16 * (rb)) & 7) * 2)
    {
        const bf16_t* E = p.Etab + (size_t)(l * 16 + g) * E_SZ;
        bf16x8 af[2][8];
#pragma unroll
        for (int rb = 0; rb < 2; ++rb)
#pragma unroll
            for (int kb = 0; kb < 8; ++kb) af[rb][kb] = *(const bf16x8*)(E + (size_t)(wave * 32 + rb * 16 + nn) * 256 + kb * 32 + kg * 8);
        u32x4 r1, r2;
        { const u32x4 r0 = S5_ULOAD(0); r1 = S5_ULOAD(1); S5_UWRITE(0, r0); } __syncthreads();
#pragma unroll 1
        for (int cb = 0; cb < 17; ++cb) {
            if (cb + 2 < 17) r2 = S5_ULOAD(cb + 2);
            f32x4 a0 = {0.f, 0.f, 0.f, 0.f}, a1 = {0.f, 0.f, 0.f, 0.f};
#pragma unroll
            for (int kb = 0; kb < 8; ++kb) { const bf16x8 bfr = S5_UFRAG(cb, kb); a0 = S5_MFMA(af[0][kb], bfr, a0); a1 = S5_MFMA(af[1][kb], bfr, a1); }
            { u32x2 w; w.x = pk2(a0[0], a0[1]); w.y = pk2(a0[2], a0[3]); *(LAS u32x2*)S5_SHADDR(cb, 0) = w; w.x = pk2(a1[0], a1[1]); w.y = pk2(a1[2], a1[3]); *(LAS u32x2*)S5_SHADDR(cb, 1) = w; }
            if (cb + 1 < 17) S5_UWRITE(cb + 1, r1);
            __syncthreads();
            r1 = r2;
        }
    }
    {
        const int dir = wave >> 2;
        float ap[2][2][2], apos[2][2][2];
#pragma unroll
        for (int rb = 0; rb < 2; ++rb)
#pragma unroll
            for (int j = 0; j < 2; ++j) {
                const int st = 16 * (wave & 3) + 8 * rb + 2 * kg + j; const float* t = p.apow + ((size_t)((l * 2 + dir) * 16 + g) * 64 + st) * 32;
                ap[rb][j][0] = t[0]; ap[rb][j][1] = t[1];
                const int e = dir == 0 ? nn : 15 - nn; apos[rb][j][0] = t[2 * e]; apos[rb][j][1] = t[2 * e + 1];
            }
        f32x4 C0 = {0.f, 0.f, 0.f, 0.f}, C1 = {0.f, 0.f, 0.f, 0.f};
#pragma unroll 1
        for (int i = 0; i < 17; ++i) {
            const int cb = i == 0 ? 16 : (dir == 0 ? i - 1 : 16 - i);
            LAS u32x2* q0 = (LAS u32x2*)S5_SHADDR(cb, 0); LAS u32x2* q1 = (LAS u32x2*)S5_SHADDR(cb, 1);
            const u32x2 s0 = *q0, s1 = *q1;
            f32x4 x0 = {__uint_as_float(s0.x << 16), __uint_as_float(s0.x & 0xffff0000u), __uint_as_float(s0.y << 16), __uint_as_float(s0.y & 0xffff0000u)};
            f32x4 x1 = {__uint_as_float(s1.x << 16), __uint_as_float(s1.x & 0xffff0000u), __uint_as_float(s1.y << 16), __uint_as_float(s1.y & 0xffff0000u)};
            if (dir == 0) { scan_tile<0>(x0, C0, ap[0], apos[0], lane, nn); scan_tile<0>(x1, C1, ap[1], apos[1], lane, nn); }
            else { scan_tile<1>(x0, C0, ap[0], apos[0], lane, nn); scan_tile<1>(x1, C1, ap[1], apos[1], lane, nn); }
            u32x2 w; w.x = pk2(x0[0], x0[1]); w.y = pk2(x0[2], x0[3]); *q0 = w; w.x = pk2(x1[0], x1[1]); w.y = pk2(x1[2], x1[3]); *q1 = w;
        }
    }
    __syncthreads();
    {
        const bf16_t* Tt = p.Ttab + (size_t)(l * 16 + g) * TT_SZ; const bf16_t* F = p.Ftab + (size_t)(l * 16 + g) * F_SZ;
        bf16x8 at[2][8], afq[2][8];
#pragma unroll
        for (int rb = 0; rb < 2; ++rb) {
            const int t = wave * 2 + rb;
#pragma unroll
            for (int kb = 0; kb < 8; ++kb) {
                const int s = 2 * kb + (kg >> 1), half = kg & 1, ti = t - s + 15;
                at[rb][kb] = *(const bf16x8*)(Tt + (size_t)(ti * 16 + nn) * 16 + half * 8);
                afq[rb][kb] = *(const bf16x8*)(F + (size_t)((kb >> 2) * 256 + t * 16 + nn) * 128 + (kb & 3) * 32 + kg * 8);
            }
        }
        const float* dsk = p.s5_d + l * 256 + g * 16 + kg * 4;
        const float d0 = dsk[0], d1 = dsk[1], d2 = dsk[2], d3 = dsk[3];
        u32x4 r0 = S5_ULOAD(0), r1 = S5_ULOAD(1), r2 = S5_ULOAD(2);
        S5_UWRITE(0, r0); __syncthreads();
#pragma unroll
        for (int cb = 0; cb < 17; ++cb) {
            if (cb + 3 < 17) r0 = S5_ULOAD(cb + 3);
            const int n = cb * 16 + nn;
            f32x4 a0 = {0.f, 0.f, 0.f, 0.f}, a1 = {0.f, 0.f, 0.f, 0.f};
#pragma unroll
            for (int kb = 0; kb < 8; ++kb) { const bf16x8 bfr = S5_UFRAG(cb, kb); a0 = S5_MFMA(at[0][kb], bfr, a0); a1 = S5_MFMA(at[1][kb], bfr, a1); }
#pragma unroll
            for (int kb = 0; kb < 8; ++kb) { const bf16x8 hf = *(const LAS bf16x8*)(HIN + n * 512 + (((kb * 4 + kg) ^ nn) * 16)); a0 = S5_MFMA(afq[0][kb], hf, a0); a1 = S5_MFMA(afq[1][kb], hf, a1); }
#pragma unroll
            for (int rb = 0; rb < 2; ++rb) {
                const int t = wave * 2 + rb; const f32x4 a = rb == 0 ? a0 : a1;
                const u32x2 uu = *(const LAS u32x2*)(UT + (cb & 1) * 8192 + nn * 512 + (((t * 2 + (kg >> 1)) ^ nn) * 16) + (kg & 1) * 8);
                const float u0 = __uint_as_float(uu.x << 16), u1 = __uint_as_float(uu.x & 0xffff0000u), u2 = __uint_as_float(uu.y << 16), u3 = __uint_as_float(uu.y & 0xffff0000u);
                u32x2 w; w.x = pk2(gelu_tanh(a[0] + d0 * u0), gelu_tanh(a[1] + d1 * u1)); w.y = pk2(gelu_tanh(a[2] + d2 * u2), gelu_tanh(a[3] + d3 * u3));
                *(u32x2*)(p.ys5 + (rowb + n * 16 + t) * 256 + g * 16 + kg * 4) = w;
            }
            if (cb + 1 < 17) S5_UWRITE(cb + 1, r1);
            __syncthreads();
            r1 = r2; r2 = r0;
        }
    }
#undef S5_ULOAD
#undef S5_UWRITE
#undef S5_UFRAG
#undef S5_SHADDR
}
}
#define XB_TMO      128
#define XB_XCNT(j)  (256  + 64 * (j))
#define XB_XSUB(j)  (1280 + 64 * (j))
#define XB_XGEN(j)  (2304 + 64 * (j))
#define XB_TOP      3328
#define XB_TOPGEN   3392
#define XCD_BAR_WORDS 3456
#define XB_SPIN_CAP (1u << 18)
constexpr int CW_BAR = 4096;
constexpr int CTL_ZERO_BYTES = 65536;
constexpr int CW_QUEUE = 8192;
__device__ __forceinline__ unsigned xb_ld(unsigned* p)              { return __hip_atomic_load(p, __ATOMIC_RELAXED, __HIP_MEMORY_SCOPE_AGENT); }
__device__ __forceinline__ unsigned xb_add(unsigned* p, unsigned v) { return __hip_atomic_fetch_add(p, v, __ATOMIC_RELAXED, __HIP_MEMORY_SCOPE_AGENT); }
__device__ __forceinline__ unsigned xb_xcc_id() { return (unsigned)__builtin_amdgcn_s_getreg((3 << 11) | 20) & 0xFu; }
#define XB_SPIN(cond, bar) do { unsigned _sp = 0; while (cond) { __builtin_amdgcn_s_sleep(1); \
    if ((++_sp & 255u) == 0u) { if (xb_ld(&(bar)[XB_TMO])) break; if (_sp > XB_SPIN_CAP) { atomicAdd(&(bar)[XB_TMO], 1u); break; } } } } while (0)
__device__ __forceinline__ void xcd_barrier_post(unsigned* bar, bool leader) { if (leader) (void)xb_add(&bar[XB_XCNT(xb_xcc_id())], 1u); }
__device__ __forceinline__ void xcd_barrier_complete(unsigned* bar, unsigned x, unsigned& nloc, unsigned& nx) {
    const unsigned G = gridDim.x * gridDim.y * gridDim.z;
    unsigned sum, cnt, mine, sp = 0u;
    for (;;) {
        sum = 0u; cnt = 0u; mine = 0u;
#pragma unroll
        for (unsigned j = 0; j < 16; ++j) { const unsigned c = xb_ld(&bar[XB_XCNT(j)]); sum += c; cnt += (c > 0u) ? 1u : 0u; mine = (j == x) ? c : mine; }
        if (sum == G) break;
        __builtin_amdgcn_s_sleep(1);
        if ((++sp & 255u) == 0u) { if (xb_ld(&bar[XB_TMO])) break; if (sp > XB_SPIN_CAP) { atomicAdd(&bar[XB_TMO], 1u); break; } }
    }
    nloc = mine > 0u ? mine : 1u; nx = cnt > 0u ? cnt : 1u;
}
__device__ __forceinline__ void xcd_barrier(unsigned* bar, volatile LAS unsigned* st, bool leader) {
    asm volatile("s_waitcnt vmcnt(0)" ::: "memory");
    __syncthreads();
    if (leader) {
        const unsigned x = xb_xcc_id();
        __builtin_amdgcn_s_waitcnt(0);
        unsigned nloc = st[0], nx = st[1];
        if (nloc == 0u) { xcd_barrier_complete(bar, x, nloc, nx); st[0] = nloc; st[1] = nx; }
        const unsigned old = xb_add(&bar[XB_XSUB(x)], 1u);
        const unsigned gen = old / nloc;
        if (old + 1u == (gen + 1u) * nloc) {
            __builtin_amdgcn_fence(__ATOMIC_RELEASE, "agent");
            asm volatile("s_waitcnt vmcnt(0)" ::: "memory");
            const unsigned og = xb_add(&bar[XB_TOP], 1u);
            const unsigned tg = og / nx;
            if (og + 1u == (tg + 1u) * nx) xb_add(&bar[XB_TOPGEN], 1u);
            else XB_SPIN(xb_ld(&bar[XB_TOPGEN]) == tg, bar);
            __builtin_amdgcn_fence(__ATOMIC_ACQUIRE, "agent");
            xb_add(&bar[XB_XGEN(x)], 1u);
            asm volatile("s_waitcnt vmcnt(0)" ::: "memory");
        } else {
            XB_SPIN(xb_ld(&bar[XB_XGEN(x)]) == gen, bar);
            __builtin_amdgcn_fence(__ATOMIC_ACQUIRE, "agent");
            asm volatile("s_waitcnt vmcnt(0)" ::: "memory");
        }
    }
    __syncthreads();
}
constexpr int LDS_MISC = 155648;
constexpr int LDS_BYTES = 155648 + 256;
__device__ __forceinline__ void ph_inproj(const Params& p, int l, LAS unsigned char* lds, int G, int bx, int tid) {
    pg8::Gemm g{p.A, p.Win_t + (size_t)l * NP * D, MT, NP, D}; pg8::StaticOrder So; So.init(MT, NP, G, bx);
    pg8::EpiInProj E{p.P, p.tabA, p.tabB, p.qn_g + l * 64, p.kn_g + l * 64};
    pg8::gemm_phase<pg8::EpiInProj, pg8::StaticOrder, true, true>(lds, g, So, E, tid);
}
__device__ __forceinline__ void ph_outproj(const Params& p, int l, LAS unsigned char* lds, int G, int bx, int tid) {
    const int M = l == NL - 1 ? MT : MT;
    pg8::Gemm g{p.A, p.Wout_t + (size_t)l * D * D, M, D, D}; pg8::StaticOrder So; So.init(M, D, G, bx);
    pg8::EpiOutProj E{p.xl, p.xc, p.mod + (size_t)l * 5 * 3 * D};
    pg8::gemm_phase<pg8::EpiOutProj, pg8::StaticOrder, true, true>(lds, g, So, E, tid);
}
__device__ __forceinline__ void ph_glu(const Params& p, int l, LAS unsigned char* lds, int G, int bx, int tid) {
    pg8::Gemm g{p.ys5, p.Wglu_t + (size_t)l * 512 * 256, MT, 512, 256}; pg8::StaticOrder So; So.init(MT, 512, G, bx);
    pg8::EpiGlu E{p.A, p.P};
    pg8::gemm_phase<pg8::EpiGlu, pg8::StaticOrder, true, true>(lds, g, So, E, tid);
}
struct Ctx { int tid, lane, wave, G, bx, gw, ngw, v; };
__device__ __forceinline__ Ctx make_ctx(int wave0) {
    Ctx c; c.wave = opaque_s(wave0); c.lane = (int)__builtin_amdgcn_mbcnt_hi(~0u, __builtin_amdgcn_mbcnt_lo(~0u, (unsigned)opaque_v(0))); c.tid = c.wave * 64 + c.lane;
    c.G = opaque_s((int)gridDim.x); c.bx = opaque_s((int)blockIdx.x); c.gw = c.bx * NWAVES + c.wave; c.ngw = c.G * NWAVES;
    c.v = (c.G % 8 == 0) ? (c.bx % 8) * (c.G / 8) + (c.bx / 8) : c.bx;
    return c;
}
#define GRID_SYNC() do { const Ctx cb_ = make_ctx(wave0); xcd_barrier((unsigned*)(opaque_p(ka.ws) + O_CTL) + CW_BAR, (volatile LAS unsigned*)(lds + LDS_MISC), cb_.tid == 0); } while (0)
__global__ void __launch_bounds__(NTHR, 2) mega(KArgs ka) {
    extern __shared__ __attribute__((aligned(16))) unsigned char lds_raw[];
    LAS unsigned char* lds = (LAS unsigned char*)lds_raw;
    const int wave0 = __builtin_amdgcn_readfirstlane((int)threadIdx.x >> 6);
    if (threadIdx.x < 64) ((LAS unsigned*)(lds + LDS_MISC))[threadIdx.x] = 0u;
    __syncthreads();
    xcd_barrier_post((unsigned*)(ka.ws + O_CTL) + CW_BAR, threadIdx.x == 0);
    { const Params pp = make_params(ka, true);
      { const Ctx c = make_ctx(wave0); phase_prologue(pp, ka, lds, c.gw, c.ngw, c.wave, c.lane); s5m::build_a(pp, c.gw, c.ngw, c.lane); }
      cg::this_grid().sync();
      { const Ctx c = make_ctx(wave0); s5m::build_b(pp, c.gw, c.ngw, c.lane); phase_rows(pp, -1, 0, c.gw, c.ngw, c.lane); } }
    GRID_SYNC();
#pragma nounroll
    for (int l = 0; l < NL; ++l) {
        { const Ctx c = make_ctx(wave0); const Params p = make_params(ka, false); ph_inproj(p, l, lds, c.G, c.bx, c.tid); }
        GRID_SYNC();
        { const Ctx c = make_ctx(wave0); const Params p = make_params(ka, false); const att::LayerConst lc = att::make_lc(p, l);
          for (int u = c.v; u < 256; u += c.G) att::unit_a(p, lc, u, lds, c.tid); }
        { const Ctx c = make_ctx(wave0); const Params p = make_params(ka, false); const att::LayerConst lc = att::make_lc(p, l);
          for (int u = c.v; u < 256; u += c.G) att::unit_b(p, lc, u, lds, c.tid); }
#define QUEUE_POP(word, idxvar) do { const Ctx cq_ = make_ctx(wave0); volatile LAS unsigned* qw_ = (volatile LAS unsigned*)(lds + LDS_MISC + 64); \
            if (cq_.tid == 0) qw_[0] = __hip_atomic_fetch_add((unsigned*)(opaque_p(ka.ws) + O_CTL) + (word), 1u, __ATOMIC_RELAXED, __HIP_MEMORY_SCOPE_AGENT); \
            __syncthreads(); idxvar = __builtin_amdgcn_readfirstlane((int)qw_[0]); __syncthreads(); } while (0)
#pragma nounroll
        for (;;) { int idx; QUEUE_POP(CW_QUEUE + 128 * l, idx); if (idx >= NB * 16) break;
            const Ctx c = make_ctx(wave0); const Params p = make_params(ka, false); s5m::unit(p, l, idx >> 4, idx & 15, lds, c.tid); }
#pragma nounroll
        for (;;) { int idx; QUEUE_POP(CW_QUEUE + 128 * l + 64, idx); if (idx >= 256 + (l < NL - 1 ? 48 : 0)) break;
            const Ctx c = make_ctx(wave0); const Params p = make_params(ka, false); const att::LayerConst lc = att::make_lc(p, l);
            if (idx < 256) att::unit_c(p, lc, idx, lds, c.tid); else att::unit_ctx(p, lc, idx - 256, lds, c.tid); }
        GRID_SYNC();
        { const Ctx c = make_ctx(wave0); const Params p = make_params(ka, false); ph_glu(p, l, lds, c.G, c.bx, c.tid); }
        GRID_SYNC();
        { const Ctx c = make_ctx(wave0); const Params p = make_params(ka, false); ph_outproj(p, l, lds, c.G, c.bx, c.tid); }
        GRID_SYNC();
        { const Ctx c = make_ctx(wave0); const Params p = make_params(ka, false); phase_rows(p, l, l + 1, c.gw, c.ngw, c.lane); }
        if (l + 1 < NL) GRID_SYNC();
    }
}

extern "C" void kernel_launch(void* const* d_in, const int* in_sizes, int n_in, void* d_out, int out_size, void* d_ws, size_t ws_size, hipStream_t stream) {
    static int grid = 0;
    if (grid == 0) {
        int dev = 0, cus = 0, per_cu = 0;
        (void)hipGetDevice(&dev); (void)hipDeviceGetAttribute(&cus, hipDeviceAttributeMultiprocessorCount, dev);
        (void)hipFuncSetAttribute((const void*)mega, hipFuncAttributeMaxDynamicSharedMemorySize, LDS_BYTES);
        if (hipOccupancyMaxActiveBlocksPerMultiprocessor(&per_cu, (const void*)mega, NTHR, LDS_BYTES) != hipSuccess || per_cu < 1) { per_cu = 1; (void)hipGetLastError(); }
        if (per_cu > 1) per_cu = 1;
        grid = (cus > 0 ? cus : 256) * per_cu;
    }
    KArgs ka{};
    for (int i = 0; i < 27; ++i) ka.in[i] = (const float*)d_in[i];
    ka.out = (float*)d_out; ka.ws = (unsigned char*)d_ws;
    if (O_END > ws_size) { fprintf(stderr, "kernel_launch: workspace too small: need %zu have %zu\n", (size_t)O_END, ws_size); return; }
    (void)hipMemsetAsync((unsigned char*)d_ws + O_CTL, 0, CTL_ZERO_BYTES, stream);
    void* args[] = {&ka};
    hipError_t e = hipLaunchCooperativeKernel((const void*)mega, dim3(grid), dim3(NTHR), args, LDS_BYTES, stream);
    if (e != hipSuccess) fprintf(stderr, "cooperative launch failed: %s (grid %d)\n", hipGetErrorString(e), grid);
}
```

Baseline: 2.664 ms.

## Replace group A attention with pipelined DMA-fed kernel and rework prologue table builds

Swaps the group-A attention unit, both the latent and context variants, for a new hand-scheduled flash-attention path. It uses global_load_lds DMA into a triple-buffered K/V ring, 32x32x16 MFMAs with interleaved exp and pack, transposed LDS reads for V, and lazy softmax rescaling that only fires when the running max exceeds a threshold. The prologue adaLN GEMV now splits the K dimension across the 8 waves with an LDS reduction. The S5 lambda-power table is re-laid out so build_b can use vector loads, and the work distribution in build_a and build_b is changed. These aim to cut attention latency and prologue cost, but bring complex inline asm scheduling, rely on the lazy-rescale threshold for numerical accuracy, and modify the opaque pointer helper.

```diff
diff --git a/kernel.hip b/kernel.hip
--- a/kernel.hip
+++ b/kernel.hip
@@ -66,7 +66,7 @@
 constexpr size_t O_DISC = O_SMALL + al256((size_t)sm_off(18) * 4);
 constexpr size_t O_LAMV = O_DISC + al256((size_t)NL * 2 * 16 * 64 * 34 * 4);
 constexpr size_t O_END = O_LAMV + 256;
-template <class Tp> __device__ __forceinline__ Tp* opaque_p(Tp* x) { asm volatile("" : "+s"(x)); return x; }
+template <class Tp> __device__ __forceinline__ Tp* opaque_p(Tp* x) { long z = 0; asm volatile("" : "+s"(z)); return (Tp*)((char*)x + z); }
 __device__ __forceinline__ Params make_params(const KArgs& ka, bool prologue) {
     Params p;
     const float** f = (const float**)&p;
@@ -417,14 +417,25 @@
     LAS float* scr = (LAS float*)(lds + 20480 + wave * 9216);
     for (int i = threadIdx.x; i < 5 * D; i += NTHR) { const float v = i < 4 * D ? p.c[i] : p.c_ctx[i - 4 * D]; sc5[i] = v / (1.f + expf(-v)); }
     __syncthreads();
-    for (int it = gw; it < NL * 48; it += ngw) {
-        const int l = it / 48, j = (it % 48) * 64 + lane;
-        const float* w = p.w_ada + (size_t)l * D * 3 * D + j;
-        float a0 = 0.f, a1 = 0.f, a2 = 0.f, a3 = 0.f, a4 = 0.f;
+    {
+        LAS float* red = (LAS float*)(lds + 20480 + 8 * 9216);
+        const int bx = gw >> 3, G = ngw >> 3;
+        for (int it = bx; it < NL * 48; it += G) {
+            const int l = it / 48, j = (it % 48) * 64 + lane;
+            const float* w = p.w_ada + (size_t)l * D * 3 * D + j;
+            float a0 = 0.f, a1 = 0.f, a2 = 0.f, a3 = 0.f, a4 = 0.f;
 #pragma unroll 8
-        for (int k = 0; k < D; ++k) { const float wv = w[(size_t)k * 3 * D]; a0 += sc5[k] * wv; a1 += sc5[D + k] * wv; a2 += sc5[2 * D + k] * wv; a3 += sc5[3 * D + k] * wv; a4 += sc5[4 * D + k] * wv; }
-        const float bb = p.b_ada[l * 3 * D + j]; float* o = p.mod + (size_t)l * 5 * 3 * D + j;
-        o[0] = a0 + bb; o[3 * D] = a1 + bb; o[6 * D] = a2 + bb; o[9 * D] = a3 + bb; o[12 * D] = a4 + bb;
+            for (int k = wave * 128; k < wave * 128 + 128; ++k) { const float wv = w[(size_t)k * 3 * D]; a0 += sc5[k] * wv; a1 += sc5[D + k] * wv; a2 += sc5[2 * D + k] * wv; a3 += sc5[3 * D + k] * wv; a4 += sc5[4 * D + k] * wv; }
+            red[(wave * 5 + 0) * 64 + lane] = a0; red[(wave * 5 + 1) * 64 + lane] = a1; red[(wave * 5 + 2) * 64 + lane] = a2; red[(wave * 5 + 3) * 64 + lane] = a3; red[(wave * 5 + 4) * 64 + lane] = a4;
+            __syncthreads();
+            if (wave < 5) {
+                float s = p.b_ada[l * 3 * D + j];
+#pragma unroll
+                for (int w8 = 0; w8 < 8; ++w8) s += red[(w8 * 5 + wave) * 64 + lane];
+                p.mod[((size_t)l * 5 + wave) * 3 * D + j] = s;
+            }
+            __syncthreads();
+        }
     }
     if (gw == 0 && lane < NL) {
         float d1 = 0.f, d2 = 0.f;
@@ -486,6 +497,218 @@
             }
         }
     }
+}
+namespace att2 {
+typedef unsigned short bf16;
+using bf16x8=__attribute__((ext_vector_type(8)))short;
+using s16x4=__attribute__((ext_vector_type(4)))short;
+using f32x16=__attribute__((ext_vector_type(16)))float;
+#define SBAR() __builtin_amdgcn_sched_barrier(0)
+__device__ __forceinline__ int crow(int r,int hi){return (r&3)+8*(r>>2)+4*hi;}
+#define SBAR() __builtin_amdgcn_sched_barrier(0)
+__device__ __forceinline__ void cmask(f32x16&p0,f32x16&p1,int jb,int qrel,int hi){
+  const float NEG=-INFINITY; int kb=64*jb+4*hi;
+  #pragma unroll
+  for(int r=0;r<16;++r){int kv=kb+(r&3)+8*(r>>2); if(kv>qrel)p0[r]=NEG; if(kv+32>qrel)p1[r]=NEG;}
+}
+
+constexpr int NW=8,QBLK=32,QB=256,KVBLK=64,DM=NP;
+constexpr int NSLOT=3, SLOTB=8192;
+constexpr int LDS_K=0, LDS_V=NSLOT*SLOTB, LDS_WS=2*NSLOT*SLOTB, LDS_OST=LDS_WS+NW*64*4, LDS_BYTES=LDS_OST+NW*8192;
+constexpr float C2=0.125f*1.4426950408889634f;
+__device__ __forceinline__ void glds16(const void*gsrc,unsigned lds_dst){unsigned keep;
+  asm volatile("s_mov_b32 %0, m0\n\ts_mov_b32 m0, %2\n\ts_nop 0\n\tglobal_load_lds_dwordx4 %1, off\n\ts_mov_b32 m0, %0":"=&s"(keep):"v"(gsrc),"s"(lds_dst):"memory");}
+__device__ __forceinline__ float max3f(float a,float b,float c){float r;asm("v_max3_f32 %0, %1, %2, %3":"=v"(r):"v"(a),"v"(b),"v"(c));return r;}
+__device__ __forceinline__ float max2f(float a,float b){float r;asm("v_max_f32_e32 %0, %1, %2":"=v"(r):"v"(a),"v"(b));return r;}
+__device__ __forceinline__ float fadd_s(float a,float b){float r;asm("v_add_f32_e32 %0, %1, %2":"=v"(r):"v"(a),"v"(b));return r;}
+__device__ __forceinline__ float fsub_s(float a,float b){float r;asm("v_sub_f32_e32 %0, %1, %2":"=v"(r):"v"(a),"v"(b));return r;}
+typedef float f32x2_t __attribute__((ext_vector_type(2))); typedef __bf16 bf16x2_t __attribute__((ext_vector_type(2)));
+__device__ __forceinline__ unsigned cvtpk_s(float lo,float hi){f32x2_t v={lo,hi};bf16x2_t b=__builtin_convertvector(v,bf16x2_t);return __builtin_bit_cast(unsigned,b);}
+#define WAIT_BAR(N) asm volatile("s_waitcnt vmcnt(" #N ") lgkmcnt(0)\n\ts_barrier":::"memory")
+
+typedef __attribute__((address_space(3))) const char* lds_cptr;
+__device__ __forceinline__ void qkt(f32x16&p0,f32x16&p1,lds_cptr Kslot,const bf16x8*qr,const f32x16&negm,int r32,int hi){
+  const lds_cptr kb=Kslot+hi*1024+r32*16;
+  #pragma unroll
+  for(int d0=0;d0<4;++d0){
+    const bf16x8 b0=*(const __attribute__((address_space(3))) bf16x8*)(kb+d0*2048);
+    const bf16x8 b1=*(const __attribute__((address_space(3))) bf16x8*)(kb+d0*2048+512);
+    if(d0==0){p0=__builtin_amdgcn_mfma_f32_32x32x16_bf16(b0,qr[0],negm,0,0,0);p1=__builtin_amdgcn_mfma_f32_32x32x16_bf16(b1,qr[0],negm,0,0,0);}
+    else{p0=__builtin_amdgcn_mfma_f32_32x32x16_bf16(b0,qr[d0],p0,0,0,0);p1=__builtin_amdgcn_mfma_f32_32x32x16_bf16(b1,qr[d0],p1,0,0,0);}}
+}
+typedef short v4i16_t __attribute__((ext_vector_type(4)));
+__device__ __forceinline__ void kload8(bf16x8*kf,lds_cptr kp){
+  kf[0]=*(const __attribute__((address_space(3))) bf16x8*)(kp);      kf[1]=*(const __attribute__((address_space(3))) bf16x8*)(kp+512);
+  kf[2]=*(const __attribute__((address_space(3))) bf16x8*)(kp+2048); kf[3]=*(const __attribute__((address_space(3))) bf16x8*)(kp+2560);
+  kf[4]=*(const __attribute__((address_space(3))) bf16x8*)(kp+4096); kf[5]=*(const __attribute__((address_space(3))) bf16x8*)(kp+4608);
+  kf[6]=*(const __attribute__((address_space(3))) bf16x8*)(kp+6144); kf[7]=*(const __attribute__((address_space(3))) bf16x8*)(kp+6656);
+}
+__device__ __forceinline__ void kload2(bf16x8*kf,lds_cptr kp,int j){ kf[2*j]=*(const __attribute__((address_space(3))) bf16x8*)(kp+j*2048); kf[2*j+1]=*(const __attribute__((address_space(3))) bf16x8*)(kp+j*2048+512); }
+__device__ __forceinline__ s16x4 vtr(lds_cptr p){ return __builtin_bit_cast(s16x4,__builtin_amdgcn_ds_read_tr16_b64_v4i16((__attribute__((address_space(3))) v4i16_t*)p)); }
+__device__ __forceinline__ float rowmax(const f32x16&p0,const f32x16&p1){
+  float a=max3f(p0[0],p0[1],p1[0]),b=max3f(p0[2],p0[3],p1[1]);a=max3f(a,p1[2],p1[3]);
+  #pragma unroll
+  for(int r=4;r<16;r+=4){a=max3f(a,p0[r],p0[r+1]);b=max3f(b,p0[r+2],p0[r+3]);a=max3f(a,p1[r],p1[r+1]);b=max3f(b,p1[r+2],p1[r+3]);}
+  const float m=max2f(a,b);
+  auto rr=__builtin_amdgcn_permlane32_swap(__float_as_uint(m),__float_as_uint(m),false,false);
+  return max2f(__uint_as_float(rr[0]),__uint_as_float(rr[1]));
+}
+__device__ __forceinline__ void pv(f32x16*o,int vb,bf16x8 pa0,bf16x8 pa1,bf16x8 pa2,bf16x8 pa3){
+  #pragma unroll
+  for(int d0=0;d0<2;++d0){s16x4 lo[4],hi[4];
+    #pragma unroll
+    for(int ks=0;ks<4;++ks){
+      asm volatile("ds_read_b64_tr_b16 %0,%1 offset:%c2":"=&v"(lo[ks]):"v"(vb),"i"(d0*4096+ks*1024):"memory");
+      asm volatile("ds_read_b64_tr_b16 %0,%1 offset:%c2":"=&v"(hi[ks]):"v"(vb),"i"(d0*4096+ks*1024+512):"memory");}
+    asm volatile("s_waitcnt lgkmcnt(0)":::"memory");SBAR();
+    #define PK(k) (bf16x8){lo[k][0],lo[k][1],lo[k][2],lo[k][3],hi[k][0],hi[k][1],hi[k][2],hi[k][3]}
+    o[d0]=__builtin_amdgcn_mfma_f32_32x32x16_bf16(pa0,PK(0),o[d0],0,0,0);
+    o[d0]=__builtin_amdgcn_mfma_f32_32x32x16_bf16(pa1,PK(1),o[d0],0,0,0);
+    o[d0]=__builtin_amdgcn_mfma_f32_32x32x16_bf16(pa2,PK(2),o[d0],0,0,0);
+    o[d0]=__builtin_amdgcn_mfma_f32_32x32x16_bf16(pa3,PK(3),o[d0],0,0,0);
+    #undef PK
+  }
+}
+
+template<int THRL> __device__ __forceinline__ void attn_unit(const bf16*Qw0,const bf16*__restrict__ Kh,const bf16*__restrict__ Vh,int NT,const bf16*Gw0,bf16*Yw0,LAS unsigned char*ldsp,int tid_in){
+  const int tid=opaque_v(tid_in),lane=tid&63,r32=lane&31,hi=lane>>5; const int wid=__builtin_amdgcn_readfirstlane(tid>>6);
+  const bf16*Qw=Qw0+(long)(wid*QBLK)*DM;
+  char*shm=(char*)ldsp;
+  const unsigned lds0=(unsigned)(uintptr_t)shm;
+  LAS float*wsf=(LAS float*)(ldsp+LDS_WS)+wid*64;
+  const bf16*ksrc=Kh+(long)lane*DM+wid*8;
+  const bf16*vsrc=Vh+(long)(16*(wid&3)+(lane>>2))*DM+(wid>>2)*32+(lane&3)*8;
+  const unsigned kdst=lds0+LDS_K+wid*1024, vdst=lds0+LDS_V+wid*1024;
+  #define DMA_K(t,slot) glds16(ksrc+(long)(t)*KVBLK*DM,(unsigned)__builtin_amdgcn_readfirstlane(kdst+(slot)))
+  #define DMA_V(t,slot) glds16(vsrc+(long)(t)*KVBLK*DM,(unsigned)__builtin_amdgcn_readfirstlane(vdst+(slot)))
+  const int vb0=(int)(lds0+LDS_V)+((lane>>4)&1)*32+(lane&3)*8+(4*hi+((lane&15)>>2))*64;
+  const lds_cptr Kbase=(lds_cptr)ldsp+LDS_K; bf16x8 kf[8];
+  const lds_cptr shm3=(lds_cptr)shm; const lds_cptr kp0=shm3+LDS_K+hi*1024+r32*16; const lds_cptr vp0=shm3+LDS_V+((lane>>4)&1)*32+(lane&3)*8+(4*hi+((lane&15)>>2))*64;
+  DMA_K(0,0);DMA_V(0,0);DMA_K(1,SLOTB);
+  bf16x8 qr[4];
+  #pragma unroll
+  for(int d0=0;d0<4;++d0)qr[d0]=*reinterpret_cast<const bf16x8*>(&Qw[(long)r32*DM+d0*16+hi*8]);
+  float mhat=0.f,l_reg=0.f;f32x16 o[2];o[0]=f32x16{};o[1]=f32x16{};f32x16 negm=f32x16{};asm volatile("":"+v"(negm));
+  #define CMASK(P0,P1,t) do{}while(0)
+  bool resc=false;
+  #define START(P0,P1) do{ const float rm=rowmax(P0,P1); resc=false; \
+    { const float dl=rm; mhat=fadd_s(mhat,dl); \
+      _Pragma("unroll") for(int r=0;r<16;++r){P0[r]=fsub_s(P0[r],dl);P1[r]=fsub_s(P1[r],dl);} \
+      _Pragma("unroll") for(int r=0;r<16;++r)negm[r]=-mhat; asm volatile("":"+v"(negm)); } \
+    _Pragma("unroll") for(int r=0;r<16;++r)P0[r]=__builtin_amdgcn_exp2f(P0[r]); }while(0)
+  #define RESC() do{ if(resc){ asm volatile("s_waitcnt lgkmcnt(0)":::"memory"); \
+      _Pragma("unroll") for(int d_=0;d_<2;++d_) _Pragma("unroll") for(int r=0;r<16;++r)o[d_][r]*=wsf[crow(r,hi)]; } }while(0)
+  f32x16 pA0,pA1,pB0,pB1;
+  int sl_prev=0,sl_cur=0,sl_next=SLOTB;
+  #define ROT() do{sl_prev=sl_cur;sl_cur=sl_next;sl_next=(sl_next==(NSLOT-1)*SLOTB)?0:sl_next+SLOTB;}while(0)
+  DMA_K(2,2*SLOTB);
+  WAIT_BAR(3);
+  qkt(pA0,pA1,Kbase,qr,negm,r32,hi);asm volatile("s_nop 15\n\ts_nop 7":"+v"(pA0),"+v"(pA1));CMASK(pA0,pA1,0);
+  START(pA0,pA1);
+  _Pragma("unroll") for(int r=0;r<16;++r)pA1[r]=__builtin_amdgcn_exp2f(pA1[r]);
+  WAIT_BAR(0);
+  DMA_K(3,0);DMA_V(1,SLOTB);
+  ROT();
+  kload8(kf,kp0+sl_cur);
+  WAIT_BAR(2);
+  s16x4 vlo[8],vhi[8]; u32x4 pw0,pw1,pw2,pw3;
+  #define PKW(P,B) cvtpk_s(P[B],P[B+1])
+  #define PAF(k) __builtin_bit_cast(bf16x8,pw##k)
+  #define VFR(i) (bf16x8){vlo[i][0],vlo[i][1],vlo[i][2],vlo[i][3],vhi[i][0],vhi[i][1],vhi[i][2],vhi[i][3]}
+  #define PIN(x) asm volatile("":"+v"(x))
+  #define MX3(a,b,c) __builtin_fmaxf(__builtin_fmaxf((a),(b)),(c))
+  #define GAPA(MF,A0,A1,A2,A3,W0,W1,PW) do{ MF; sacc+=A0; sacc+=A1; sacc+=A2; sacc+=A3; PIN(sacc); W0; W1; PIN(PW); SBAR(); }while(0)
+  #define EX(v) __builtin_amdgcn_exp2f(v)
+  #define GAPB(MF,X,B) do{ MF; X[B]=EX(X[B]); X[B+1]=EX(X[B+1]); X[B+2]=EX(X[B+2]); X[B+3]=EX(X[B+3]); PIN(X); SBAR(); }while(0)
+  #define VRD(i) do{ vlo[i]=vtr(vp_+(((i)>>2)*4096+((i)&3)*1024)); vhi[i]=vtr(vp_+(((i)>>2)*4096+((i)&3)*1024+512)); }while(0)
+  #define KRD(G,j) do{ if(G){ kload2(kf,kp0+sl_next,j); SBAR(); } }while(0)
+  #define STEP(C0,C1,P0,P1,t,GK,GV,GL) do{ SBAR(); \
+    const lds_cptr vp_=vp0+sl_prev; \
+    VRD(0); SBAR(); float sacc=(P0[0]+P0[1]); \
+    GAPA(C0=__builtin_amdgcn_mfma_f32_32x32x16_bf16(kf[0],qr[0],negm,0,0,0), P0[2],P0[3],P0[4],P0[5],     pw0[0]=PKW(P0,0), pw0[1]=PKW(P0,2), pw0); \
+    VRD(4); SBAR(); GAPA(C1=__builtin_amdgcn_mfma_f32_32x32x16_bf16(kf[1],qr[0],negm,0,0,0), P0[6],P0[7],P0[8],P0[9],     pw0[2]=PKW(P0,4), pw0[3]=PKW(P0,6), pw0); \
+    VRD(1); SBAR(); GAPA(C0=__builtin_amdgcn_mfma_f32_32x32x16_bf16(kf[2],qr[1],C0,0,0,0),   P0[10],P0[11],P0[12],P0[13], pw1[0]=PKW(P0,8), pw1[1]=PKW(P0,10), pw1); \
+    VRD(5); SBAR(); GAPA(C1=__builtin_amdgcn_mfma_f32_32x32x16_bf16(kf[3],qr[1],C1,0,0,0),   P0[14],P0[15],P1[0],P1[1],   pw1[2]=PKW(P0,12),pw1[3]=PKW(P0,14), pw1); \
+    VRD(2); SBAR(); GAPA(C0=__builtin_amdgcn_mfma_f32_32x32x16_bf16(kf[4],qr[2],C0,0,0,0),   P1[2],P1[3],P1[4],P1[5],     pw2[0]=PKW(P1,0), pw2[1]=PKW(P1,2), pw2); \
+    VRD(6); SBAR(); GAPA(C1=__builtin_amdgcn_mfma_f32_32x32x16_bf16(kf[5],qr[2],C1,0,0,0),   P1[6],P1[7],P1[8],P1[9],     pw2[2]=PKW(P1,4), pw2[3]=PKW(P1,6), pw2); \
+    VRD(3); SBAR(); GAPA(C0=__builtin_amdgcn_mfma_f32_32x32x16_bf16(kf[6],qr[3],C0,0,0,0),   P1[10],P1[11],P1[12],P1[13], pw3[0]=PKW(P1,8), pw3[1]=PKW(P1,10), pw3); \
+    VRD(7); SBAR(); GAPA(C1=__builtin_amdgcn_mfma_f32_32x32x16_bf16(kf[7],qr[3],C1,0,0,0),   P1[14],P1[15],0.f,0.f,       pw3[2]=PKW(P1,12),pw3[3]=PKW(P1,14), pw3); \
+    l_reg+=sacc; \
+    if(GK){DMA_K((t)+3,sl_cur);} if(GV){DMA_V((t)+1,sl_next);} \
+    CMASK(C0,C1,t); \
+    { float a=MX3(C0[0],C0[1],C1[0]),b=MX3(C0[2],C0[3],C1[1]); a=MX3(a,C1[2],C1[3]); \
+      _Pragma("unroll") for(int r=4;r<16;r+=4){a=MX3(a,C0[r],C0[r+1]);b=MX3(b,C0[r+2],C0[r+3]);a=MX3(a,C1[r],C1[r+1]);b=MX3(b,C1[r+2],C1[r+3]);} \
+      float rm=__builtin_fmaxf(a,b); { auto rr=__builtin_amdgcn_permlane32_swap(__float_as_uint(rm),__float_as_uint(rm),false,false); rm=__builtin_fmaxf(__uint_as_float(rr[0]),__uint_as_float(rr[1])); } \
+      resc=false; \
+      if(__builtin_expect(__any(rm>(float)THRL),0)){ const float dl=__builtin_fmaxf(rm,0.f); mhat+=dl; \
+        _Pragma("unroll") for(int r=0;r<16;++r){C0[r]-=dl;C1[r]-=dl;} \
+        _Pragma("unroll") for(int r=0;r<16;++r)negm[r]=-mhat; asm volatile("":"+v"(negm)); \
+        const float f=__builtin_amdgcn_exp2f(-dl); l_reg*=f; if(hi==0)wsf[r32]=f; resc=true; } } \
+    SBAR(); \
+    GAPB(o[0]=__builtin_amdgcn_mfma_f32_32x32x16_bf16(PAF(0),VFR(0),o[0],0,0,0), C0,0); \
+    GAPB(o[1]=__builtin_amdgcn_mfma_f32_32x32x16_bf16(PAF(0),VFR(4),o[1],0,0,0), C0,4); \
+    KRD(GL,0); GAPB(o[0]=__builtin_amdgcn_mfma_f32_32x32x16_bf16(PAF(1),VFR(1),o[0],0,0,0), C0,8); \
+    KRD(GL,1); GAPB(o[1]=__builtin_amdgcn_mfma_f32_32x32x16_bf16(PAF(1),VFR(5),o[1],0,0,0), C0,12); \
+    KRD(GL,2); GAPB(o[0]=__builtin_amdgcn_mfma_f32_32x32x16_bf16(PAF(2),VFR(2),o[0],0,0,0), C1,0); \
+    KRD(GL,3); GAPB(o[1]=__builtin_amdgcn_mfma_f32_32x32x16_bf16(PAF(2),VFR(6),o[1],0,0,0), C1,4); \
+    GAPB(o[0]=__builtin_amdgcn_mfma_f32_32x32x16_bf16(PAF(3),VFR(3),o[0],0,0,0), C1,8); \
+    GAPB(o[1]=__builtin_amdgcn_mfma_f32_32x32x16_bf16(PAF(3),VFR(7),o[1],0,0,0), C1,12); \
+    }while(0)
+  int t=1;
+  #undef CMASK
+  #define CMASK(P0,P1,t) do{}while(0)
+  for(;t+5<NT;t+=2){
+    STEP(pB0,pB1,pA0,pA1,t,true,true,true);     WAIT_BAR(2); RESC(); ROT();
+    STEP(pA0,pA1,pB0,pB1,t+1,true,true,true);   WAIT_BAR(2); RESC(); ROT();
+  }
+  #undef CMASK
+  #define CMASK(P0,P1,t) do{}while(0)
+  #define ENDW(tt) do{ if((tt)+3<NT){WAIT_BAR(2);} else if((tt)+2<NT){WAIT_BAR(1);} else {WAIT_BAR(0);} }while(0)
+  for(;t+1<NT;t+=2){
+    STEP(pB0,pB1,pA0,pA1,t,(t+3<NT),(t+1<NT),(t+1<NT));       ENDW(t);   RESC(); ROT();
+    STEP(pA0,pA1,pB0,pB1,t+1,(t+4<NT),(t+2<NT),(t+2<NT));     ENDW(t+1); RESC(); ROT();
+  }
+  STEP(pB0,pB1,pA0,pA1,NT-1,false,false,false); RESC();
+  { float sacc=pB0[0]+pB0[1]; _Pragma("unroll") for(int r=2;r<16;++r)sacc+=pB0[r]; _Pragma("unroll") for(int r=0;r<16;++r)sacc+=pB1[r]; l_reg+=sacc;
+    pw0=(u32x4){PKW(pB0,0),PKW(pB0,2),PKW(pB0,4),PKW(pB0,6)};pw1=(u32x4){PKW(pB0,8),PKW(pB0,10),PKW(pB0,12),PKW(pB0,14)};pw2=(u32x4){PKW(pB1,0),PKW(pB1,2),PKW(pB1,4),PKW(pB1,6)};pw3=(u32x4){PKW(pB1,8),PKW(pB1,10),PKW(pB1,12),PKW(pB1,14)};
+    SBAR(); pv(o,vb0+sl_cur,PAF(0),PAF(1),PAF(2),PAF(3)); }
+  #undef PKW
+  #undef PAF
+  #undef VFR
+  #undef PIN
+  #undef MX3
+  #undef GAPA
+  #undef GAPB
+  #undef EX
+  #undef VRD
+  #undef KRD
+  #undef STEP
+  #undef ENDW
+  {auto rr=__builtin_amdgcn_permlane32_swap(__float_as_uint(l_reg),__float_as_uint(l_reg),false,false);l_reg=__uint_as_float(rr[0])+__uint_as_float(rr[1]);}
+  if(hi==0)wsf[32+r32]=1.f/l_reg;
+  { LAS float*ost=(LAS float*)(ldsp+LDS_OST)+wid*2048;
+    #pragma unroll
+    for(int r=0;r<16;++r){const int orow=crow(r,hi); const float a1=wsf[32+orow]; ost[orow*64+r32]=o[0][r]*a1; ost[orow*64+32+r32]=o[1][r]*a1;}
+    asm volatile("s_waitcnt lgkmcnt(0)":::"memory");
+    #pragma unroll
+    for(int i=0;i<4;++i){const int row=i*8+(lane>>3),ch=lane&7;
+      const f32x4 x0=*(const LAS f32x4*)(ost+row*64+ch*8),x1=*(const LAS f32x4*)(ost+row*64+ch*8+4);
+      const u32x4 gt=*(const u32x4*)(Gw0+(long)(wid*QBLK+row)*DM+ch*8);
+      const float v[8]={x0[0],x0[1],x0[2],x0[3],x1[0],x1[1],x1[2],x1[3]};
+      u32x4 w;
+      #pragma unroll
+      for(int e=0;e<4;++e){const float ga=__uint_as_float(gt[e]<<16),gb=__uint_as_float(gt[e]&0xffff0000u); w[e]=cvtpk_s(v[2*e]*ga,v[2*e+1]*gb);}
+      *(u32x4*)(Yw0+(long)(wid*QBLK+row)*D+ch*8)=w;} }
+  asm volatile("s_waitcnt lgkmcnt(0)\n\ts_barrier":::"memory");
+  #undef DMA_K
+  #undef DMA_V
+  #undef CMASK
+  #undef START
+  #undef RESC
+  #undef ROT
+}
+#undef SBAR
+#undef WAIT_BAR
 }
 namespace att {
 typedef short bf16x8 __attribute__((ext_vector_type(8)));
@@ -718,7 +941,9 @@
     return LayerConst{l, p.lamv[l], 1.f - lam_init};
 }
 __device__ __forceinline__ void unit_a(const Params& p, const LayerConst& lc, int uidx, LAS unsigned char* lds, int tid_in) {
-    UnitDesc u; u.var = 0; u.b = uidx >> 6; u.kvh = (uidx >> 5) & 1; u.h = u.kvh * 2 + ((uidx >> 4) & 1); u.qrow0 = (uidx & 15) * 256; u.f0 = 0; u.n0 = 68; u.f1 = 0; u.n1 = 0; attn_unit<0>(p, u, lc, lds, tid_in); }
+    const int b = uidx >> 6, kvh = (uidx >> 5) & 1, h = kvh * 2 + ((uidx >> 4) & 1), qb = uidx & 15; const size_t r0 = (size_t)b * T, rq = r0 + qb * 256;
+    att2::attn_unit<8>(p.P + rq * NP + AQ + h * 64, p.P + r0 * NP + AK + kvh * 64, p.P + r0 * NP + AV + kvh * 64, 68, p.P + rq * NP + AG + h * 64, p.A + rq * D + h * 64, lds, tid_in);
+}
 __device__ __forceinline__ void unit_b(const Params& p, const LayerConst& lc, int uidx, LAS unsigned char* lds, int tid_in) {
     UnitDesc u; u.var = 1; u.b = uidx >> 6; u.h = (uidx >> 4) & 3; u.kvh = u.h; u.qrow0 = (uidx & 15) * 256; u.f0 = 0; u.n0 = 68; u.f1 = 0; u.n1 = 0; attn_unit<1>(p, u, lc, lds, tid_in); }
 __device__ __forceinline__ void unit_c(const Params& p, const LayerConst& lc, int uidx, LAS unsigned char* lds, int tid_in) {
@@ -727,7 +952,8 @@
 __device__ __forceinline__ void unit_ctx(const Params& p, const LayerConst& lc, int uidx, LAS unsigned char* lds, int tid_in) {
     const int var = uidx >> 4, b = (uidx >> 2) & 3, h = uidx & 3;
     UnitDesc u; u.var = var; u.b = b; u.h = h; u.kvh = var == 0 ? (h >> 1) : h; u.qrow0 = S; u.f0 = 64; u.n0 = 4; u.f1 = 0; u.n1 = 0;
-    if (var == 0) attn_unit<0>(p, u, lc, lds, tid_in); else if (var == 1) attn_unit<1>(p, u, lc, lds, tid_in); else attn_unit<2>(p, u, lc, lds, tid_in);
+    if (var == 0) { const size_t rq = (size_t)b * T + S; att2::attn_unit<8>(p.P + rq * NP + AQ + h * 64, p.P + rq * NP + AK + (h >> 1) * 64, p.P + rq * NP + AV + (h >> 1) * 64, 4, p.P + rq * NP + AG + h * 64, p.A + rq * D + h * 64, lds, tid_in); }
+    else if (var == 1) attn_unit<1>(p, u, lc, lds, tid_in); else attn_unit<2>(p, u, lc, lds, tid_in);
 }
 }
 namespace s5m {
@@ -744,8 +970,8 @@
         const double nr = lr - 1.0, ni = li, den = ar * ar + ai * ai; const double cr = (nr * ar + ni * ai) / den, ci = (ni * ar - nr * ai) / den;
         dsc[0] = (float)lr; dsc[1] = (float)li;
         for (int c = 0; c < 16; ++c) { const double br = p.b_re[ip * 16 + c], bi = p.b_im[ip * 16 + c]; dsc[2 + c] = (float)(cr * br - ci * bi); dsc[18 + c] = (float)(cr * bi + ci * br); }
-        double pr = 1.0, pi = 0.0; float* lp = p.lampow + ip * 34;
-        for (int k = 0; k <= 16; ++k) { lp[2 * k] = (float)pr; lp[2 * k + 1] = (float)pi; if (k < 16) { const double tr = pr * lr - pi * li, ti = pr * li + pi * lr; pr = tr; pi = ti; } }
+        double pr = 1.0, pi = 0.0; float* lp = p.lampow + ((size_t)ig * 17 * 64 + (it & 63)) * 2;
+        for (int k = 0; k <= 16; ++k) { lp[(size_t)k * 128] = (float)pr; lp[(size_t)k * 128 + 1] = (float)pi; if (k < 16) { const double tr = pr * lr - pi * li, ti = pr * li + pi * lr; pr = tr; pi = ti; } }
         const double a_r = pr, a_i = pi; double qr = pr, qi = pi; float* ap = p.apow + ip * 32;
         for (int j = 1; j <= 16; ++j) { ap[2 * (j - 1)] = (float)qr; ap[2 * (j - 1) + 1] = (float)qi; const double tr = qr * a_r - qi * a_i, ti = qr * a_i + qi * a_r; qr = tr; qi = ti; }
     }
@@ -755,11 +981,13 @@
     for (int it = gw * 64 + lane; it < NE; it += ngw * 64) {
         {
             const int half = it & 1, s = (it >> 1) & 15, row = (it >> 5) & 127, dir = (it >> 12) & 1, lg = it >> 13, g = lg & 15, l = lg >> 4;
-            const int part = row & 1, st = row >> 1; const size_t ip = (size_t)((l * 2 + dir) * 16 + g) * 64 + st;
-            const int k = dir == 0 ? 15 - s : s; const float wr = p.lampow[ip * 34 + 2 * k], wi = p.lampow[ip * 34 + 2 * k + 1];
+            const int part = row & 1, st = row >> 1; const size_t ig = (size_t)((l * 2 + dir) * 16 + g), ip = ig * 64 + st;
+            const int k = dir == 0 ? 15 - s : s; const float wr = p.lampow[((ig * 17 + k) * 64 + st) * 2], wi = p.lampow[((ig * 17 + k) * 64 + st) * 2 + 1];
+            const f32x4 b0 = *(const f32x4*)(p.disc + ip * 34 + 2 + half * 8), b1 = *(const f32x4*)(p.disc + ip * 34 + 2 + half * 8 + 4), c0 = *(const f32x4*)(p.disc + ip * 34 + 18 + half * 8), c1 = *(const f32x4*)(p.disc + ip * 34 + 18 + half * 8 + 4);
+            const float br[8] = {b0[0], b0[1], b0[2], b0[3], b1[0], b1[1], b1[2], b1[3]}, bi[8] = {c0[0], c0[1], c0[2], c0[3], c1[0], c1[1], c1[2], c1[3]};
             float v[8];
 #pragma unroll
-            for (int c = 0; c < 8; ++c) { const float br = p.disc[ip * 34 + 2 + half * 8 + c], bi = p.disc[ip * 34 + 18 + half * 8 + c]; v[c] = part == 0 ? wr * br - wi * bi : wr * bi + wi * br; }
+            for (int c = 0; c < 8; ++c) v[c] = part == 0 ? wr * br[c] - wi * bi[c] : wr * bi[c] + wi * br[c];
             u32x4 o; o.x = pk2(v[0], v[1]); o.y = pk2(v[2], v[3]); o.z = pk2(v[4], v[5]); o.w = pk2(v[6], v[7]);
             *(u32x4*)(p.Etab + (size_t)it * 8) = o;
         }
@@ -767,13 +995,12 @@
             const int k8 = it & 15, row = (it >> 4) & 255, dir = (it >> 12) & 1, lg = it >> 13, g = lg & 15, l = lg >> 4;
             const int st0 = k8 * 4, t = row >> 4, c = row & 15; const size_t ig = (size_t)((l * 2 + dir) * 16 + g);
             const int k = dir == 0 ? t + 1 : 16 - t;
+            const f32x4 w0 = *(const f32x4*)(p.lampow + ((ig * 17 + k) * 64 + st0) * 2), w1 = *(const f32x4*)(p.lampow + ((ig * 17 + k) * 64 + st0) * 2 + 4);
+            const f32x4 cr = *(const f32x4*)(p.c_re + (ig * 16 + c) * 64 + st0), ci = *(const f32x4*)(p.c_im + (ig * 16 + c) * 64 + st0);
+            const float wr[4] = {w0[0], w0[2], w1[0], w1[2]}, wi[4] = {w0[1], w0[3], w1[1], w1[3]};
             float v[8];
 #pragma unroll
-            for (int j = 0; j < 4; ++j) {
-                const size_t ip = ig * 64 + st0 + j; const float wr = p.lampow[ip * 34 + 2 * k], wi = p.lampow[ip * 34 + 2 * k + 1];
-                const float cr = p.c_re[(ig * 16 + c) * 64 + st0 + j], ci = p.c_im[(ig * 16 + c) * 64 + st0 + j];
-                v[2 * j] = cr * wr - ci * wi; v[2 * j + 1] = -(cr * wi + ci * wr);
-            }
+            for (int j = 0; j < 4; ++j) { v[2 * j] = cr[j] * wr[j] - ci[j] * wi[j]; v[2 * j + 1] = -(cr[j] * wi[j] + ci[j] * wr[j]); }
             u32x4 o; o.x = pk2(v[0], v[1]); o.y = pk2(v[2], v[3]); o.z = pk2(v[4], v[5]); o.w = pk2(v[6], v[7]);
             *(u32x4*)(p.Ftab + (size_t)it * 8) = o;
         }
@@ -1007,10 +1234,10 @@
     pg8::EpiGlu E{p.A, p.P};
     pg8::gemm_phase<pg8::EpiGlu, pg8::StaticOrder, true, true>(lds, g, So, E, tid);
 }
-struct Ctx { int tid, lane, wave, G, bx, gw, ngw, v; };
+struct Ctx { int tid, lane, wave, G, bx, gw, gv, ngw, v; };
 __device__ __forceinline__ Ctx make_ctx(int wave0) {
     Ctx c; c.wave = opaque_s(wave0); c.lane = (int)__builtin_amdgcn_mbcnt_hi(~0u, __builtin_amdgcn_mbcnt_lo(~0u, (unsigned)opaque_v(0))); c.tid = c.wave * 64 + c.lane;
-    c.G = opaque_s((int)gridDim.x); c.bx = opaque_s((int)blockIdx.x); c.gw = c.bx * NWAVES + c.wave; c.ngw = c.G * NWAVES;
+    c.G = opaque_s((int)gridDim.x); c.bx = opaque_s((int)blockIdx.x); c.gw = c.bx * NWAVES + c.wave; c.gv = c.wave * c.G + c.bx; c.ngw = c.G * NWAVES;
     c.v = (c.G % 8 == 0) ? (c.bx % 8) * (c.G / 8) + (c.bx / 8) : c.bx;
     return c;
 }
@@ -1023,9 +1250,9 @@
     __syncthreads();
     xcd_barrier_post((unsigned*)(ka.ws + O_CTL) + CW_BAR, threadIdx.x == 0);
     { const Params pp = make_params(ka, true);
-      { const Ctx c = make_ctx(wave0); phase_prologue(pp, ka, lds, c.gw, c.ngw, c.wave, c.lane); s5m::build_a(pp, c.gw, c.ngw, c.lane); }
+      { const Ctx c = make_ctx(wave0); phase_prologue(pp, ka, lds, c.gw, c.ngw, c.wave, c.lane); s5m::build_a(pp, c.gv, c.ngw, c.lane); }
       cg::this_grid().sync();
-      { const Ctx c = make_ctx(wave0); s5m::build_b(pp, c.gw, c.ngw, c.lane); phase_rows(pp, -1, 0, c.gw, c.ngw, c.lane); } }
+      { const Ctx c = make_ctx(wave0); s5m::build_b(pp, c.gv, c.ngw, c.lane); phase_rows(pp, -1, 0, c.gw, c.ngw, c.lane); } }
     GRID_SYNC();
 #pragma nounroll
     for (int l = 0; l < NL; ++l) {
```

Measured after the change: 2.579 ms. 1.03x faster.
